# Optimization experiments

Measured on AMD Instinct MI355X. Metric: run time of the kernel, lower is better.

The kernel has to match this reference:

```python
import math
import numpy as np
import jax
import jax.numpy as jnp
from jax import lax

D_MODEL = 1024
BATCH = 2
SEQ = 8192
DEPTH = 2

CTX_LEN = 256
GRID_W = 64
N_EVEN = (DEPTH + 1) // 2
N_ODD = DEPTH // 2

SSD_HEADS = 16
SSD_HEAD_DIM = 64
SSD_WIDTH = SSD_HEADS * SSD_HEAD_DIM
SSD_GROUPS = 2
SSD_STATE = 128
SSD_CHUNK = 128
CONV_K = 5
CONV_CH = SSD_WIDTH + 2 * SSD_GROUPS * SSD_STATE

GLA_HEADS = 4
GLA_KEY_DIM = 128
GLA_VAL_DIM = 256
GLA_K = GLA_HEADS * GLA_KEY_DIM
GLA_V = GLA_HEADS * GLA_VAL_DIM
GLA_RANK = 16
GLA_GATE_NORMALIZER = 16.0
GLA_CHUNK = 64

E_SPLITS = (SSD_WIDTH, CONV_CH, 2 * SSD_HEADS, GLA_K, GLA_K, GLA_V, GLA_V, 2 * GLA_RANK)
E_IN = SSD_WIDTH + CONV_CH + 2 * SSD_HEADS + 2 * GLA_K + 2 * GLA_V + 2 * GLA_RANK
E_MIX = SSD_WIDTH + GLA_V

ATT_HEADS = 16
ATT_KV_HEADS = 4
ATT_GROUP = ATT_HEADS // ATT_KV_HEADS
ATT_HEAD_DIM = 128
ATT_W = ATT_HEADS * ATT_HEAD_DIM
ATT_KV_W = ATT_KV_HEADS * ATT_HEAD_DIM
WINDOW = 128
ATT_BLOCK = 128
ROPE_BASE = 10000.0
ROPE_FREQS = ATT_HEAD_DIM // 4
O_IN = 2 * ATT_KV_W + 2 * ATT_W
NORM_EPS = 1e-6


def rms_norm(t, g):
    tf = t.astype(jnp.float32)
    y = tf * lax.rsqrt(jnp.mean(tf * tf, axis=-1, keepdims=True) + NORM_EPS)
    return (y * g.astype(jnp.float32)).astype(t.dtype)


def split_cols(t, sizes):
    idx = np.cumsum(np.array(sizes))[:-1].tolist()
    return jnp.split(t, idx, axis=-1)


def _flip(t):
    return jnp.flip(t, axis=1)


def adaln(cvec, w, b):
    mod = (jnp.dot(jax.nn.silu(cvec), w) + b)[:, None, :]
    return jnp.split(mod, 3, axis=-1)


def centered_dwconv(t, w, b):
    half = (w.shape[0] - 1) // 2
    out = lax.conv_general_dilated(t, w.astype(t.dtype)[:, None, :], window_strides=(1,), padding=[(half, half)],
                                   dimension_numbers=('NWC', 'WIO', 'NWC'), feature_group_count=t.shape[-1])
    return out + b.astype(t.dtype)


def ssd_scan(xs, dt, a, bm, cm, init):
    bsz, seq, _, hd = xs.shape
    T = SSD_CHUNK
    nc = seq // T
    G, R, N = SSD_GROUPS, SSD_HEADS // SSD_GROUPS, SSD_STATE
    xdt = (xs * dt[..., None]).reshape(bsz, nc, T, G, R, hd)
    cs = jnp.cumsum((dt * a).reshape(bsz, nc, T, G, R), axis=2)
    bm = bm.reshape(bsz, nc, T, G, N)
    cm = cm.reshape(bsz, nc, T, G, N)
    incl = jnp.tril(jnp.ones((T, T), bool))[:, :, None, None]
    seg = jnp.exp(jnp.where(incl, cs[:, :, :, None] - cs[:, :, None, :], -jnp.inf))
    cb = jnp.einsum('bcign,bcjgn->bcijg', cm, bm)
    y_diag = jnp.einsum('bcijg,bcijgr,bcjgrp->bcigrp', cb, seg, xdt)
    u = jnp.einsum('bctgn,bctgr,bctgrp->bcgrpn', bm, jnp.exp(cs[:, :, -1:] - cs), xdt)
    chunk_decay = jnp.exp(cs[:, :, -1])

    def step(state, inp):
        d, uc = inp
        return d[..., None, None] * state + uc, state

    final, starts = lax.scan(step, init, (jnp.moveaxis(chunk_decay, 1, 0), jnp.moveaxis(u, 1, 0)))
    starts = jnp.moveaxis(starts, 0, 1)
    y_off = jnp.einsum('bcign,bcigr,bcgrpn->bcigrp', cm, jnp.exp(cs), starts)
    return (y_diag + y_off).reshape(bsz, seq, SSD_HEADS, hd), final


def ssd_mixer(z, xbc, dt_raw, conv_w, conv_b, dt_bias, a_log, d_skip, norm_g, init):
    bsz, seq, _ = z.shape
    xbc = jax.nn.silu(centered_dwconv(xbc, conv_w, conv_b))
    xs, bm, cm = split_cols(xbc, (SSD_WIDTH, SSD_GROUPS * SSD_STATE, SSD_GROUPS * SSD_STATE))
    xs = xs.reshape(bsz, seq, SSD_HEADS, SSD_HEAD_DIM)
    bm = bm.reshape(bsz, seq, SSD_GROUPS, SSD_STATE)
    cm = cm.reshape(bsz, seq, SSD_GROUPS, SSD_STATE)
    dt = jax.nn.softplus(dt_raw.reshape(bsz, seq, 2, SSD_HEADS) + dt_bias.astype(jnp.float32))
    a = -jnp.exp(a_log.astype(jnp.float32))
    y_f, fin_f = ssd_scan(xs, dt[:, :, 0], a[0], bm, cm, init[0])
    y_b, fin_b = ssd_scan(_flip(xs), _flip(dt[:, :, 1]), a[1], _flip(bm), _flip(cm), init[1])
    y = y_f + _flip(y_b) + d_skip.astype(jnp.float32)[:, None] * xs
    gsz = SSD_WIDTH // SSD_GROUPS
    y = y.reshape(bsz, seq, SSD_GROUPS, gsz) * jax.nn.silu(z).reshape(bsz, seq, SSD_GROUPS, gsz)
    y = rms_norm(y, norm_g.reshape(SSD_GROUPS, gsz))
    return y.reshape(bsz, seq, SSD_WIDTH), (fin_f, fin_b)


def gla_scan(q, k, v, lg, init):
    bsz, seq, nh, dk = q.shape
    dv = v.shape[-1]
    T = GLA_CHUNK
    nc = seq // T
    q = q.reshape(bsz, nc, T, nh, dk) * (dk ** -0.5)
    k = k.reshape(bsz, nc, T, nh, dk)
    v = v.reshape(bsz, nc, T, nh, dv)
    cs = jnp.cumsum(lg.reshape(bsz, nc, T, nh, dk), axis=2)
    q_dec = q * jnp.exp(cs)
    att = jnp.einsum('bcihd,bcjhd->bchij', q_dec, k * jnp.exp(-cs))
    att = jnp.where(jnp.tril(jnp.ones((T, T), bool)), att, 0.0)
    o_intra = jnp.einsum('bchij,bcjhe->bcihe', att, v)
    u = jnp.einsum('bcthd,bcthe->bchde', k * jnp.exp(cs[:, :, -1:] - cs), v)
    chunk_decay = jnp.exp(cs[:, :, -1])

    def step(state, inp):
        d, uc = inp
        return d[..., None] * state + uc, state

    final, starts = lax.scan(step, init, (jnp.moveaxis(chunk_decay, 1, 0), jnp.moveaxis(u, 1, 0)))
    starts = jnp.moveaxis(starts, 0, 1)
    o_inter = jnp.einsum('bcthd,bchde->bcthe', q_dec, starts)
    return (o_intra + o_inter).reshape(bsz, seq, nh, dv), final


def gla_mixer(q, k, v, g, g_lr, gate_w, gate_b, norm_g, init):
    bsz, seq, _ = q.shape
    lr = g_lr.reshape(bsz, seq, 2, GLA_RANK)
    logits = jnp.einsum('bldr,drk->bldk', lr, gate_w.astype(jnp.float32)) + gate_b.astype(jnp.float32)
    lg = (jax.nn.log_sigmoid(logits) / GLA_GATE_NORMALIZER).reshape(bsz, seq, 2, GLA_HEADS, GLA_KEY_DIM)
    qh = q.reshape(bsz, seq, GLA_HEADS, GLA_KEY_DIM)
    kh = k.reshape(bsz, seq, GLA_HEADS, GLA_KEY_DIM)
    vh = v.reshape(bsz, seq, GLA_HEADS, GLA_VAL_DIM)
    o_f, fin_f = gla_scan(qh, kh, vh, lg[:, :, 0], init[0])
    o_b, fin_b = gla_scan(_flip(qh), _flip(kh), _flip(vh), _flip(lg[:, :, 1]), init[1])
    o = rms_norm(o_f + _flip(o_b), norm_g.reshape(GLA_HEADS, GLA_VAL_DIM)).reshape(bsz, seq, GLA_V)
    return o * jax.nn.silu(g), (fin_f, fin_b)


def even_layer(x, xc, c, c_ctx, norm_g, mod_w, mod_b, w_in, conv_w, conv_b, dt_bias, a_log, d_skip,
               ssd_norm, gla_gate_w, gla_gate_b, gla_norm, w_out, update_ctx):
    f32 = jnp.float32

    def branch_inputs(stream, cvec):
        shift, scale, gate = adaln(cvec, mod_w, mod_b)
        h = rms_norm(stream, norm_g) * (1 + scale) + shift
        return [p.astype(f32) for p in split_cols(jnp.dot(h, w_in), E_SPLITS)], gate

    def mixers(parts, ssd_init, gla_init):
        z, xbc, dt_raw, q, k, v, g, g_lr = parts
        y_ssd, ssd_fin = ssd_mixer(z, xbc, dt_raw, conv_w, conv_b, dt_bias, a_log, d_skip, ssd_norm, ssd_init)
        y_gla, gla_fin = gla_mixer(q, k, v, g, g_lr, gla_gate_w, gla_gate_b, gla_norm, gla_init)
        return jnp.concatenate([y_ssd, y_gla], axis=-1), ssd_fin, gla_fin

    bsz = x.shape[0]
    ssd0 = jnp.zeros((bsz, SSD_GROUPS, SSD_HEADS // SSD_GROUPS, SSD_HEAD_DIM, SSD_STATE), f32)
    gla0 = jnp.zeros((bsz, GLA_HEADS, GLA_KEY_DIM, GLA_VAL_DIM), f32)
    ctx_parts, ctx_gate = branch_inputs(xc, c_ctx[None])
    y_c, ssd_fin, gla_fin = mixers(ctx_parts, (ssd0, ssd0), (gla0, gla0))
    lat_parts, lat_gate = branch_inputs(x, c)
    y, _, _ = mixers(lat_parts, ssd_fin, gla_fin)
    x = x + (lat_gate * jnp.dot(y, w_out)).astype(x.dtype)
    if update_ctx:
        xc = xc + (ctx_gate * jnp.dot(y_c, w_out)).astype(xc.dtype)
    return x, xc


def axial_rope_tables(seq):
    rows = seq // GRID_W
    row = jnp.repeat(jnp.arange(rows, dtype=jnp.float32), GRID_W)
    col = jnp.tile(jnp.arange(GRID_W, dtype=jnp.float32), rows)
    inv = 1.0 / (ROPE_BASE ** (jnp.arange(ROPE_FREQS, dtype=jnp.float32) / ROPE_FREQS))
    ang = jnp.stack([row[:, None] * inv, col[:, None] * inv], axis=1)
    return jnp.cos(ang), jnp.sin(ang)


def apply_axial_rope(t, cos, sin):
    bsz, seq, nh, dh = t.shape
    t = t.reshape(bsz, seq, nh, 2, 2, ROPE_FREQS)
    t1, t2 = t[..., 0, :], t[..., 1, :]
    cs = cos[None, :, None]
    sn = sin[None, :, None]
    return jnp.stack([t1 * cs - t2 * sn, t2 * cs + t1 * sn], axis=-2).reshape(bsz, seq, nh, dh)


def _heads(t, n):
    return t.reshape(t.shape[0], t.shape[1], n, ATT_HEAD_DIM)


def band_blocks(t, nb):
    tp = jnp.pad(t, ((0, 0), (ATT_BLOCK, ATT_BLOCK), (0, 0), (0, 0)))
    tp = tp.reshape(t.shape[0], nb + 2, ATT_BLOCK, t.shape[2], t.shape[3])
    return jnp.concatenate([tp[:, :-2], tp[:, 1:-1], tp[:, 2:]], axis=2)


def band_mask(nb, seq):
    qpos = jnp.arange(nb)[:, None] * ATT_BLOCK + jnp.arange(ATT_BLOCK)[None]
    kpos = (jnp.arange(nb)[:, None] - 1) * ATT_BLOCK + jnp.arange(3 * ATT_BLOCK)[None]
    inside = (kpos >= 0) & (kpos < seq)
    return (jnp.abs(qpos[:, :, None] - kpos[:, None, :]) <= WINDOW) & inside[:, None, :]


def attend_with_sink(qb, key_sets, sink):
    scores = []
    for k, _, mask in key_sets:
        spec = 'bnqhgd,bnkhd->bnhgqk' if k.ndim == 5 else 'bnqhgd,bkhd->bnhgqk'
        s = jnp.einsum(spec, qb, k)
        if mask is not None:
            s = jnp.where(mask[None, :, None, None], s, -jnp.inf)
        scores.append(s)
    sink_l = sink.reshape(ATT_KV_HEADS, ATT_GROUP)[None, None, :, :, None, None]
    m = sink_l
    for s in scores:
        m = jnp.maximum(m, jnp.max(s, axis=-1, keepdims=True))
    denom = jnp.exp(sink_l - m)[..., 0]
    out = 0.0
    for s, (_, v, _) in zip(scores, key_sets):
        p = jnp.exp(s - m)
        denom = denom + jnp.sum(p, axis=-1)
        spec = 'bnhgqk,bnkhd->bnqhgd' if v.ndim == 5 else 'bnhgqk,bkhd->bnqhgd'
        out = out + jnp.einsum(spec, p, v)
    return out / jnp.moveaxis(denom, -1, 2)[..., None]


def odd_layer(x, xc, c, c_ctx, norm_g, mod_w, mod_b, w_in, q_norm, k_norm, sink, w_out, update_ctx):
    f32 = jnp.float32
    bsz, seq, _ = x.shape
    n_ctx = xc.shape[1]
    scale = ATT_HEAD_DIM ** -0.5
    sink = sink.astype(f32)
    c_shift, c_scale, c_gate = adaln(c_ctx[None], mod_w, mod_b)
    hc = rms_norm(xc, norm_g) * (1 + c_scale) + c_shift
    k_c, v_c = split_cols(jnp.dot(hc, w_in[:, :2 * ATT_KV_W]), (ATT_KV_W, ATT_KV_W))
    k_c = rms_norm(_heads(k_c, ATT_KV_HEADS), k_norm).astype(f32)
    v_c = _heads(v_c, ATT_KV_HEADS).astype(f32)
    shift, mscale, gate = adaln(c, mod_w, mod_b)
    h = rms_norm(x, norm_g) * (1 + mscale) + shift
    k, v, q, g = split_cols(jnp.dot(h, w_in), (ATT_KV_W, ATT_KV_W, ATT_W, ATT_W))
    cos, sin = axial_rope_tables(seq)
    q = apply_axial_rope(rms_norm(_heads(q, ATT_HEADS), q_norm).astype(f32), cos, sin)
    k = apply_axial_rope(rms_norm(_heads(k, ATT_KV_HEADS), k_norm).astype(f32), cos, sin)
    v = _heads(v, ATT_KV_HEADS).astype(f32)
    nb = seq // ATT_BLOCK
    qb = (q * scale).reshape(bsz, nb, ATT_BLOCK, ATT_KV_HEADS, ATT_GROUP, ATT_HEAD_DIM)
    o = attend_with_sink(qb, [(band_blocks(k, nb), band_blocks(v, nb), band_mask(nb, seq)), (k_c, v_c, None)], sink)
    o = o.reshape(bsz, seq, ATT_W) * jax.nn.silu(g.astype(f32))
    x = x + (gate * jnp.dot(o, w_out)).astype(x.dtype)
    if update_ctx:
        q_c, g_c = split_cols(jnp.dot(hc, w_in[:, 2 * ATT_KV_W:]), (ATT_W, ATT_W))
        q_c = rms_norm(_heads(q_c, ATT_HEADS), q_norm).astype(f32) * scale
        o_c = attend_with_sink(q_c.reshape(bsz, 1, n_ctx, ATT_KV_HEADS, ATT_GROUP, ATT_HEAD_DIM), [(k_c, v_c, None)], sink)
        o_c = o_c.reshape(bsz, n_ctx, ATT_W) * jax.nn.silu(g_c.astype(f32))
        xc = xc + (c_gate * jnp.dot(o_c, w_out)).astype(xc.dtype)
    return x, xc


def setup_inputs(seed: int = 0) -> dict:
    key = jax.random.key(seed)
    keys = list(jax.random.split(key, 32))
    f32 = jnp.float32

    def normal(shape, s):
        return jax.random.normal(keys.pop(), shape, f32) * s

    def gain(shape):
        return 1.0 + normal(shape, 0.02)

    E, O, D = N_EVEN, N_ODD, D_MODEL
    dt0 = jnp.exp(jax.random.uniform(keys.pop(), (E, 2, SSD_HEADS), f32, math.log(1e-3), math.log(1e-1)))
    a_log = jnp.log(jax.random.uniform(keys.pop(), (E, 2, SSD_HEADS), f32, 1.0, 16.0))
    return {
        'x': normal((BATCH, SEQ, D), 1.0),
        'c': normal((BATCH, D), 1.0),
        'ctx': normal((BATCH, CTX_LEN, D), 1.0),
        'c_ctx': normal((D,), 1.0),
        'e_norm': gain((E, D)),
        'e_mod_w': normal((E, D, 3 * D), 0.5 * D ** -0.5),
        'e_mod_b': normal((E, 3 * D), 0.02),
        'e_w_in': normal((E, D, E_IN), D ** -0.5),
        'e_conv_w': normal((E, CONV_K, CONV_CH), CONV_K ** -0.5),
        'e_conv_b': normal((E, CONV_CH), 0.02),
        'e_dt_bias': dt0 + jnp.log(-jnp.expm1(-dt0)),
        'e_a_log': a_log,
        'e_d_skip': gain((E, SSD_HEADS)),
        'e_ssd_norm': gain((E, SSD_WIDTH)),
        'e_gla_gate_w': normal((E, 2, GLA_RANK, GLA_K), GLA_RANK ** -0.5),
        'e_gla_gate_b': normal((E, 2, GLA_K), 0.1),
        'e_gla_norm': gain((E, GLA_V)),
        'e_w_out': normal((E, E_MIX, D), E_MIX ** -0.5),
        'o_norm': gain((O, D)),
        'o_mod_w': normal((O, D, 3 * D), 0.5 * D ** -0.5),
        'o_mod_b': normal((O, 3 * D), 0.02),
        'o_w_in': normal((O, D, O_IN), D ** -0.5),
        'o_q_norm': gain((O, ATT_HEAD_DIM)),
        'o_k_norm': gain((O, ATT_HEAD_DIM)),
        'o_sink': normal((O, ATT_HEADS), 0.5),
        'o_w_out': normal((O, ATT_W, D), ATT_W ** -0.5),
    }


def reference(x, c, ctx, c_ctx, e_norm, e_mod_w, e_mod_b, e_w_in, e_conv_w, e_conv_b, e_dt_bias, e_a_log,
              e_d_skip, e_ssd_norm, e_gla_gate_w, e_gla_gate_b, e_gla_norm, e_w_out, o_norm, o_mod_w, o_mod_b,
              o_w_in, o_q_norm, o_k_norm, o_sink, o_w_out):
    xc = ctx
    for i in range(DEPTH):
        update_ctx = i < DEPTH - 1
        j = i // 2
        if i % 2 == 0:
            x, xc = even_layer(x, xc, c, c_ctx, e_norm[j], e_mod_w[j], e_mod_b[j], e_w_in[j], e_conv_w[j],
                               e_conv_b[j], e_dt_bias[j], e_a_log[j], e_d_skip[j], e_ssd_norm[j],
                               e_gla_gate_w[j], e_gla_gate_b[j], e_gla_norm[j], e_w_out[j], update_ctx)
        else:
            x, xc = odd_layer(x, xc, c, c_ctx, o_norm[j], o_mod_w[j], o_mod_b[j], o_w_in[j], o_q_norm[j],
                              o_k_norm[j], o_sink[j], o_w_out[j], update_ctx)
    return x
```

## Files before the change

### kernel.hip

```cpp
#include <hip/hip_runtime.h>
#include <hip/hip_cooperative_groups.h>
#include <stdint.h>
#include <math.h>
#include <cstdio>
namespace cg = cooperative_groups;
#ifndef PROBE_SKIP
#define PROBE_SKIP 0
#endif
#ifndef PROBE_MASK
#define PROBE_MASK 0u
#endif

typedef unsigned short bf16_t;
#define DEV __device__ __forceinline__

DEV float bf2f(bf16_t v) { return __uint_as_float(((unsigned)v) << 16); }
typedef float f32x2_t __attribute__((ext_vector_type(2))); typedef __bf16 bf16x2_t __attribute__((ext_vector_type(2)));
DEV unsigned pk2(float lo, float hi) { const f32x2_t v = {lo, hi}; const bf16x2_t b = __builtin_convertvector(v, bf16x2_t); return __builtin_bit_cast(unsigned, b); }
DEV bf16_t f2bf(float f) { return (bf16_t)(pk2(f, 0.f) & 0xffffu); }
DEV float fexp(float x) { return __builtin_amdgcn_exp2f(x * 1.4426950408889634f); }
DEV float siluf(float x) { return x / (1.f + fexp(-x)); }
DEV float silu_fast(float x) { return x * __builtin_amdgcn_rcpf(1.f + fexp(-x)); }
DEV float softplusf(float x) { return x > 20.f ? x : log1pf(fexp(x)); }
DEV float logsigmoidf(float x) { return fminf(x, 0.f) - log1pf(fexp(-fabsf(x))); }

constexpr int D = 1024, NB = 2, SEQ = 8192, CTXL = 256;
constexpr int ML = NB * SEQ;
constexpr int MC = NB * CTXL;
constexpr int MA = ML + MC;
constexpr int NCH = MA / 128;
constexpr int E_IN = 5696, O_IN = 5120, E_INP = 5888;
constexpr float EPS = 1e-6f;

constexpr size_t MiB = 1u << 20;
constexpr int CW_CSQ = 8192;
constexpr size_t WS_CTL = 0;
constexpr size_t WS_SSQ1 = 64 * 1024;
constexpr size_t WS_CB = 160 * 1024;
constexpr size_t WS_MOD = 1 * MiB;
constexpr size_t WS_ROPE = 1 * MiB + 128 * 1024;
constexpr size_t WS_SDEC = 1 * MiB + 256 * 1024;
constexpr size_t WS_GDEC = 1 * MiB + 384 * 1024;
constexpr size_t WS_W1T = 2 * MiB;
constexpr size_t WS_W2T = 14 * MiB;
constexpr size_t WS_W3T = 18 * MiB;
constexpr size_t WS_W4T = 28 * MiB;
constexpr size_t WS_Y0 = 32 * MiB;
constexpr size_t WS_Q0 = 98 * MiB;
constexpr size_t WS_K0 = WS_Q0 + 16 * MiB + 512 * 1024;
constexpr size_t WS_V0 = 131 * MiB;
constexpr size_t WS_DTLR = 164 * MiB;
constexpr size_t WS_XC1 = 168 * MiB + 512 * 1024;
constexpr size_t WS_XBC = 171 * MiB;
constexpr size_t WS_STATE = 171 * MiB;
constexpr size_t WS_TAIL = 237 * MiB;
constexpr size_t WS_H1 = 98 * MiB;
constexpr size_t WS_K1 = 131 * MiB;
constexpr size_t WS_V1 = 147 * MiB + 512 * 1024;
constexpr size_t WS_Q1 = 32 * MiB;
constexpr size_t WS_G1 = 171 * MiB;

DEV int row_vec(int row) { return row < ML ? (row / SEQ) : 2; }

namespace pg8 {
constexpr int O_IN_ = 5120;
#define PG8_LAS __attribute__((address_space(3)))
typedef unsigned short bf16_t;
typedef short bf16x8 __attribute__((ext_vector_type(8)));
typedef float f32x4 __attribute__((ext_vector_type(4)));
typedef unsigned u32x4 __attribute__((ext_vector_type(4)));
constexpr int BM = 256, BK = 64, HALF = 128, HTB = HALF * BK * 2  , STAGE_BYTES = 8 * HTB, NXCD = 8, WGM = 8;

__host__ __device__ __forceinline__ int lds_byte(int r, int c) { const int st = (r >> 4) * 2 + (c >> 5), rr = r & 15, cc = c & 31, ob = rr * 64 + cc * 2; return st * 1024 + (ob ^ (((ob >> 9) & 1) << 5)); }
__host__ __device__ __forceinline__ void stage_rc(int b, int& R, int& C) { const int st = b / 1024, sb = b % 1024, swz = sb ^ (((sb >> 9) & 1) << 5); R = (st >> 1) * 16 + swz / 64; C = (st & 1) * 32 + (swz % 64) / 2; }
__host__ __device__ __forceinline__ int perm32(int rho) { const int n = rho >> 4, i = rho & 15; return 8 * (i >> 2) + 4 * n + (i & 3); }

struct Unit { int pm, pn; };
struct Gemm { const bf16_t* A; const bf16_t* Bt; int M, N, K; };

struct StaticOrder {
    int nM, nN, nwg, G, c;
    __host__ __device__ __forceinline__ void init(int M, int N, int G_, int c_) { nM = M / BM; nN = N / BM; nwg = nM * nN; G = G_; c = c_; }
    __host__ __device__ __forceinline__ bool next(int i, Unit& u) const {
        const long L = (long)i * G + c; if (L >= nwg) return false;
        int wgid = (int)L; { const int q = nwg / NXCD, r = nwg % NXCD, xcd = wgid % NXCD, off = wgid / NXCD; wgid = (xcd < r ? xcd * (q + 1) : r * (q + 1) + (xcd - r) * q) + off; }
        const int nig = WGM * nN, gid = wgid / nig, fm = gid * WGM, gsz = (nM - fm) < WGM ? (nM - fm) : WGM;
        u.pm = fm + ((wgid % nig) % gsz); u.pn = (wgid % nig) / gsz; return true;
    }
    __device__ __forceinline__ void a_ready(const Unit&) const {}
    __device__ __forceinline__ void done(const Unit&) const {}
};
__device__ __forceinline__ unsigned cvt_pk_bf16(float lo, float hi) { unsigned r; asm volatile("v_cvt_pk_bf16_f32 %0, %1, %2" : "=v"(r) : "v"(lo), "v"(hi)); return r; }
__device__ __forceinline__ float silu_e(float x) { return x * __builtin_amdgcn_rcpf(1.f + fexp(-x)); }

__device__ __forceinline__ void store_unit_bf16(const f32x4 (&acc)[2][2][4][2], bf16_t* base, int ld, int colt, bool act, const Unit& u, int wr, int wc, int fr, int fq) {
    const int row0 = u.pm * BM + wr * 64 + fr; const int col0 = colt + wc * 32 + 8 * fq;
#pragma unroll
    for (int ai = 0; ai < 2; ++ai)
#pragma unroll
        for (int m = 0; m < 4; ++m) { bf16_t* rowp = base + (size_t)(row0 + ai * HALF + m * 16) * ld + col0;
#pragma unroll
            for (int bj = 0; bj < 2; ++bj) { f32x4 v0 = acc[ai][bj][m][0], v1 = acc[ai][bj][m][1];
                if (act) { v0 = (f32x4){silu_e(v0[0]), silu_e(v0[1]), silu_e(v0[2]), silu_e(v0[3])}; v1 = (f32x4){silu_e(v1[0]), silu_e(v1[1]), silu_e(v1[2]), silu_e(v1[3])}; }
                u32x4 w; w.x = cvt_pk_bf16(v0[0], v0[1]); w.y = cvt_pk_bf16(v0[2], v0[3]); w.z = cvt_pk_bf16(v1[0], v1[1]); w.w = cvt_pk_bf16(v1[2], v1[3]);
                *(u32x4*)(rowp + bj * HALF) = w; } }
}
struct EpiProj0 {
    static constexpr bool PERM = true, AFTER_DRAIN = false;
    bf16_t *Y0, *XBC, *Q0, *K0, *V0; float* DTLR;
    __device__ __forceinline__ void operator()(const f32x4 (&acc)[2][2][4][2], const Unit& u, int wr, int wc, int fr, int fq) const {
        const int pn = u.pn;
        if (pn == 22) {
            if (wc < 2) { const int row0 = u.pm * BM + wr * 64 + fr;
#pragma unroll
                for (int ai = 0; ai < 2; ++ai)
#pragma unroll
                    for (int m = 0; m < 4; ++m) { float* rp = DTLR + (size_t)(row0 + ai * HALF + m * 16) * 64 + wc * 32 + 8 * fq; *(f32x4*)rp = acc[ai][0][m][0]; *(f32x4*)(rp + 4) = acc[ai][0][m][1]; } }
            return;
        }
        bf16_t* base; int ld, colt; bool act = false;
        if (pn < 8) { base = Y0; ld = 2048; colt = pn * 256; act = true; }
        else if (pn < 14) { base = XBC; ld = 1536; colt = (pn - 8) * 256; }
        else if (pn < 16) { base = Q0; ld = 512; colt = (pn - 14) * 256; }
        else if (pn < 18) { base = K0; ld = 512; colt = (pn - 16) * 256; }
        else { base = V0; ld = 1024; colt = (pn - 18) * 256; }
        store_unit_bf16(acc, base, ld, colt, act, u, wr, wc, fr, fq);
    }
};
struct EpiProj1 {
    static constexpr bool PERM = true, AFTER_DRAIN = false;
    bf16_t *K1, *V1, *Q1, *G1; const float *qn, *kn, *rope; PG8_LAS float* part; const float *ssq1, *cb;
    __device__ __forceinline__ void operator()(const f32x4 (&acc_)[2][2][4][2], const Unit& u, int wr, int wc, int fr, int fq) const {
        const int pn = u.pn; bf16_t* base; int ld, colt; bool act = false;
        f32x4 acc[2][2][4][2];
        { const float* cbp = cb + ((u.pm * BM) / 8192) * O_IN_ + pn * BM + wc * 32 + 8 * fq; f32x4 cbv[2][2];
#pragma unroll
          for (int bj = 0; bj < 2; ++bj)
#pragma unroll
              for (int n = 0; n < 2; ++n) cbv[bj][n] = *(const f32x4*)(cbp + bj * HALF + 4 * n);
#pragma unroll
          for (int ai = 0; ai < 2; ++ai)
#pragma unroll
              for (int m = 0; m < 4; ++m) { const float rs_ = __builtin_amdgcn_rsqf(ssq1[u.pm * BM + ai * HALF + wr * 64 + m * 16 + fr] * (1.f / 1024.f) + 1e-6f);
#pragma unroll
                  for (int bj = 0; bj < 2; ++bj)
#pragma unroll
                      for (int n = 0; n < 2; ++n) acc[ai][bj][m][n] = acc_[ai][bj][m][n] * rs_ + cbv[bj][n]; } }
        if (pn < 2) { base = K1; ld = 512; colt = pn * 256; }
        else if (pn < 4) { base = V1; ld = 512; colt = (pn - 2) * 256; }
        else if (pn < 12) { base = Q1; ld = 2048; colt = (pn - 4) * 256; }
        else { base = G1; ld = 2048; colt = (pn - 12) * 256; act = true; }
        const bool isk = pn < 2, isq = pn >= 4 && pn < 12;
        if (!(isk || isq)) { store_unit_bf16(acc, base, ld, colt, act, u, wr, wc, fr, fq); return; }
#pragma unroll
        for (int ai = 0; ai < 2; ++ai)
#pragma unroll
            for (int m = 0; m < 4; ++m)
#pragma unroll
                for (int bj = 0; bj < 2; ++bj) { const f32x4 x0 = acc[ai][bj][m][0], x1 = acc[ai][bj][m][1];
                    float s = (x0[0] * x0[0] + x0[1] * x0[1]) + (x0[2] * x0[2] + x0[3] * x0[3]) + (x1[0] * x1[0] + x1[1] * x1[1]) + (x1[2] * x1[2] + x1[3] * x1[3]);
                    s += __shfl_xor(s, 16); s += __shfl_xor(s, 32);
                    if (fq == 0) part[(ai * HALF + wr * 64 + m * 16 + fr) * 8 + bj * 4 + wc] = s; }
        asm volatile("s_waitcnt lgkmcnt(0)" ::: "memory"); __builtin_amdgcn_s_barrier(); asm volatile("" ::: "memory");
        const int a = wc >> 1, f0 = 16 * (wc & 1) + 4 * fq;
        const float* gn = (isq ? qn : kn) + a * 64 + f0;
        const f32x4 g0 = *(const f32x4*)gn, g1 = *(const f32x4*)(gn + 32);
        const float osc = isq ? 0.08838834764831845f * 1.4426950408889634f : 1.f;
        const int col0 = colt + wc * 32 + 8 * fq;
        f32x4 w_[2][2][4][2];
#pragma unroll
        for (int ai = 0; ai < 2; ++ai)
#pragma unroll
            for (int bj = 0; bj < 2; ++bj)
#pragma unroll
                for (int m = 0; m < 4; ++m) { w_[ai][bj][m][0] = acc[ai][bj][m][0]; w_[ai][bj][m][1] = acc[ai][bj][m][1]; }
#pragma unroll 1
        for (int m = 0; m < 4; ++m) {
#pragma unroll
            for (int ai = 0; ai < 2; ++ai) { const int rowl = ai * HALF + wr * 64 + m * 16 + fr, row = u.pm * BM + rowl, t = row & 8191, pos = a ? (t & 63) : (t >> 6);
                const f32x4 cs = *(const f32x4*)(rope + pos * 32 + f0), sn = *(const f32x4*)(rope + 4096 + pos * 32 + f0);
                bf16_t* rowp = base + (size_t)row * ld + col0;
#pragma unroll
                for (int bj = 0; bj < 2; ++bj) { const f32x4 p4 = *(const PG8_LAS f32x4*)(part + rowl * 8 + bj * 4);
                    const float rstd = __builtin_amdgcn_rsqf(((p4[0] + p4[1]) + (p4[2] + p4[3])) * (1.f / 128.f) + 1e-6f) * osc;
                    const f32x4 t1 = w_[ai][bj][0][0] * g0 * rstd, t2 = w_[ai][bj][0][1] * g1 * rstd;
                    const f32x4 o1 = t1 * cs - t2 * sn, o2 = t2 * cs + t1 * sn;
                    u32x4 w; w.x = cvt_pk_bf16(o1[0], o1[1]); w.y = cvt_pk_bf16(o1[2], o1[3]); w.z = cvt_pk_bf16(o2[0], o2[1]); w.w = cvt_pk_bf16(o2[2], o2[3]);
                    *(u32x4*)(rowp + bj * HALF) = w; } }
#pragma unroll
            for (int ai = 0; ai < 2; ++ai)
#pragma unroll
                for (int bj = 0; bj < 2; ++bj)
#pragma unroll
                    for (int n = 0; n < 2; ++n) { w_[ai][bj][0][n] = w_[ai][bj][1][n]; w_[ai][bj][1][n] = w_[ai][bj][2][n]; w_[ai][bj][2][n] = w_[ai][bj][3][n]; }
        }
    }
};
struct EpiResid {
    static constexpr bool PERM = false, AFTER_DRAIN = false;
    const float* res; float* out; const float* mod; bool do_store;
    __device__ __forceinline__ void operator()(const f32x4 (&acc)[2][2][4][2], const Unit& u, int wr, int wc, int fr, int fq) const {
        const int b = (u.pm * BM) / 8192; const float* gate = mod + b * 3072 + 2048;
        const int col0 = u.pn * BM + wc * 32 + 4 * fq;
        f32x4 gv[2][2];
#pragma unroll
        for (int bj = 0; bj < 2; ++bj)
#pragma unroll
            for (int n = 0; n < 2; ++n) gv[bj][n] = *(const f32x4*)(gate + col0 + bj * HALF + n * 16);
#pragma unroll
        for (int ai = 0; ai < 2; ++ai)
#pragma unroll
            for (int m = 0; m < 4; ++m) { const size_t off = (size_t)(u.pm * BM + ai * HALF + wr * 64 + m * 16 + fr) * 1024 + col0;
#pragma unroll
                for (int bj = 0; bj < 2; ++bj)
#pragma unroll
                    for (int n = 0; n < 2; ++n) { const f32x4 r = *(const f32x4*)(res + off + bj * HALF + n * 16); const f32x4 ov_ = r + gv[bj][n] * acc[ai][bj][m][n]; if (do_store) *(f32x4*)(out + off + bj * HALF + n * 16) = ov_; } }
    }
};
struct EpiResidH {
    static constexpr bool PERM = true, AFTER_DRAIN = false;
    const float* res; float* out; const float* mod0; const float* g1; const float* mod1; bf16_t* H; float* ssq1;
    __device__ __forceinline__ void operator()(const f32x4 (&acc)[2][2][4][2], const Unit& u, int wr, int wc, int fr, int fq) const {
        const int b = (u.pm * BM) / 8192; const float* gate = mod0 + b * 3072 + 2048; const float* sc1 = mod1 + b * 3072 + 1024;
        const int col0 = u.pn * BM + wc * 32 + 8 * fq;
        f32x4 gv[2][2], gs[2][2];
#pragma unroll
        for (int bj = 0; bj < 2; ++bj)
#pragma unroll
            for (int n = 0; n < 2; ++n) { const int c = col0 + bj * HALF + 4 * n; gv[bj][n] = *(const f32x4*)(gate + c); gs[bj][n] = *(const f32x4*)(g1 + c) * (*(const f32x4*)(sc1 + c) + 1.f); }
#pragma unroll
        for (int ai = 0; ai < 2; ++ai)
#pragma unroll
            for (int m = 0; m < 4; ++m) { const int row = u.pm * BM + ai * HALF + wr * 64 + m * 16 + fr; const size_t off = (size_t)row * 1024 + col0; float ss = 0.f;
#pragma unroll
                for (int bj = 0; bj < 2; ++bj) { const f32x4 x0 = *(const f32x4*)(res + off + bj * HALF) + gv[bj][0] * acc[ai][bj][m][0], x1 = *(const f32x4*)(res + off + bj * HALF + 4) + gv[bj][1] * acc[ai][bj][m][1];
                    *(f32x4*)(out + off + bj * HALF) = x0; *(f32x4*)(out + off + bj * HALF + 4) = x1;
                    ss += (x0[0] * x0[0] + x0[1] * x0[1]) + (x0[2] * x0[2] + x0[3] * x0[3]) + (x1[0] * x1[0] + x1[1] * x1[1]) + (x1[2] * x1[2] + x1[3] * x1[3]);
                    const f32x4 h0 = x0 * gs[bj][0], h1 = x1 * gs[bj][1];
                    u32x4 w; w.x = cvt_pk_bf16(h0[0], h0[1]); w.y = cvt_pk_bf16(h0[2], h0[3]); w.z = cvt_pk_bf16(h1[0], h1[1]); w.w = cvt_pk_bf16(h1[2], h1[3]);
                    *(u32x4*)(H + off + bj * HALF) = w; }
                ss += __shfl_xor(ss, 16); ss += __shfl_xor(ss, 32);
                if (fq == 0) atomicAdd(ssq1 + row, ss); }
    }
};
template <class Epi, class Sched, bool ALIGN_EPI = false, bool SP2 = false, bool RS = false>
__device__ __forceinline__ void gemm_phase(PG8_LAS unsigned char* lds, const Gemm g, const Sched& S, const Epi& E, const PG8_LAS float* rs = nullptr) {
    const int tid = threadIdx.x, wid = __builtin_amdgcn_readfirstlane(tid >> 6), lane = tid & 63, wr = wid >> 2, wc = wid & 3, fr = lane & 15, fq = lane >> 4;
    const int K = g.K, nt = K / BK;
    unsigned voffA[2], voffB[2];
#pragma unroll
    for (int i = 0; i < 2; ++i) { int R, C; stage_rc(tid * 16 + i * 8192, R, C); const int Rb = Epi::PERM ? ((R & ~31) + perm32(R & 31)) : R;
        voffA[i] = (unsigned)(R * K + C) * 2u; voffB[i] = (unsigned)(Rb * K + C) * 2u; }
    const size_t kstep = (size_t)(BK * 2);
    const size_t hstep = (size_t)HALF * K * 2;
    const size_t tstep = 2 * hstep;
    const unsigned ldsw = (unsigned)wid * 1024u;
    const int aoff = lds_byte(wr * 64 + fr, fq * 8), boff = lds_byte(wc * 32 + fr, fq * 8);
#define PG8_SA(b, h) (((b) * 2 + (h)) * HTB)
#define PG8_SB(b, h) ((4 + (b) * 2 + (h)) * HTB)
#define PG8_STAGE(bufoff, gbase, voff) do { _Pragma("unroll") for (int _i = 0; _i < 2; ++_i) \
        __builtin_amdgcn_global_load_lds((const unsigned*)((const char*)(gbase) + (voff)[_i]), (PG8_LAS unsigned*)(lds + (bufoff) + ldsw + _i * 8192), 16, 0, 0); } while (0)
#define PG8_LDA(dst, b, h) do { _Pragma("unroll") for (int m = 0; m < 4; ++m) _Pragma("unroll") for (int k = 0; k < 2; ++k) dst[m][k] = *(const PG8_LAS bf16x8*)(lds + PG8_SA(b, h) + aoff + m * 2048 + k * 1024); } while (0)
#define PG8_LDB(dst, b, h) do { _Pragma("unroll") for (int n = 0; n < 2; ++n) _Pragma("unroll") for (int k = 0; k < 2; ++k) dst[n][k] = *(const PG8_LAS bf16x8*)(lds + PG8_SB(b, h) + boff + n * 2048 + k * 1024); } while (0)
#define PG8_MMA(ai, bj, At, Bt) do { __builtin_amdgcn_s_setprio(1); _Pragma("unroll") for (int m = 0; m < 4; ++m) _Pragma("unroll") for (int n = 0; n < 2; ++n) _Pragma("unroll") for (int k = 0; k < 2; ++k) \
        acc[ai][bj][m][n] = __builtin_amdgcn_mfma_f32_16x16x32_bf16(Bt[n][k], At[m][k], acc[ai][bj][m][n], 0, 0, 0); __builtin_amdgcn_s_setprio(0); } while (0)
#define PG8_WAIT_V(n) asm volatile("s_waitcnt vmcnt(" #n ")" ::: "memory")
#define PG8_WAIT_L(n) asm volatile("s_waitcnt lgkmcnt(" #n ")" ::: "memory")
#define PG8_BAR __builtin_amdgcn_s_barrier()
#define PG8_SCHED __builtin_amdgcn_sched_barrier(0)
    Unit cur, nxt; int ui = 0;
    if (!S.next(0, cur)) return;
    f32x4 acc[2][2][4][2];
#pragma unroll
    for (int a = 0; a < 2; ++a)
#pragma unroll
        for (int b = 0; b < 2; ++b)
#pragma unroll
            for (int m = 0; m < 4; ++m)
#pragma unroll
                for (int n = 0; n < 2; ++n) acc[a][b][m][n] = (f32x4){0.f, 0.f, 0.f, 0.f};
    bf16x8 At[4][2], B0[2][2], B1[2][2];
    const char* cA = (const char*)g.A + (size_t)cur.pm * tstep; const char* cB = (const char*)g.Bt + (size_t)cur.pn * tstep;
    S.a_ready(cur);
    if constexpr (SP2) {
        PG8_STAGE(PG8_SB(0, 0), cB, voffB); PG8_STAGE(PG8_SB(0, 1), cB + hstep, voffB); PG8_STAGE(PG8_SA(0, 0), cA, voffA); PG8_STAGE(PG8_SA(0, 1), cA + hstep, voffA);
        if (wr == 1) PG8_BAR;
        PG8_WAIT_V(2); PG8_BAR;
        PG8_STAGE(PG8_SB(1, 0), cB + kstep, voffB); PG8_STAGE(PG8_SA(1, 0), cA + kstep, voffA); PG8_STAGE(PG8_SB(1, 1), cB + hstep + kstep, voffB);
        PG8_WAIT_V(6); PG8_BAR;
    } else {
        PG8_STAGE(PG8_SB(0, 0), cB, voffB); PG8_STAGE(PG8_SA(0, 0), cA, voffA); PG8_STAGE(PG8_SB(0, 1), cB + hstep, voffB); PG8_STAGE(PG8_SA(0, 1), cA + hstep, voffA);
        if (wr == 1) PG8_BAR;
        PG8_WAIT_V(4); PG8_BAR;
        PG8_STAGE(PG8_SB(1, 0), cB + kstep, voffB); PG8_STAGE(PG8_SA(1, 0), cA + kstep, voffA); PG8_STAGE(PG8_SB(1, 1), cB + hstep + kstep, voffB);
        PG8_WAIT_V(6); PG8_BAR;
    }
    for (;;) {
        const bool has_next = S.next(ui + 1, nxt);
        const char* nA = has_next ? (const char*)g.A + (size_t)nxt.pm * tstep : cA; const char* nB = has_next ? (const char*)g.Bt + (size_t)nxt.pn * tstep : cB;
        for (int t = 0; t < nt; t += 2) {
            if constexpr (RS) { if (t == 8 || t == 16) { const int sel = (t == 16);
#pragma unroll
                for (int ai = 0; ai < 2; ++ai)
#pragma unroll
                    for (int m = 0; m < 4; ++m) { const float sc = rs[(ai * HALF + wr * 64 + m * 16 + fr) * 2 + sel];
#pragma unroll
                        for (int bj = 0; bj < 2; ++bj)
#pragma unroll
                            for (int n = 0; n < 2; ++n) acc[ai][bj][m][n] = acc[ai][bj][m][n] * sc; } } }
            const bool last = (t == nt - 2);
            const char* a1 = cA + (size_t)(t + 1) * kstep;
            const char* a2 = last ? nA : cA + (size_t)(t + 2) * kstep; const char* b2 = last ? nB : cB + (size_t)(t + 2) * kstep;
            const char* a3 = a2 + kstep; const char* b3 = b2 + kstep;
            if (last && has_next) S.a_ready(nxt);
            if constexpr (SP2) {
            PG8_LDB(B0, 0, 0); PG8_LDB(B1, 0, 1); PG8_SCHED; PG8_LDA(At, 0, 0); PG8_STAGE(PG8_SA(1, 1), a1 + hstep, voffA);
            PG8_WAIT_V(8); PG8_WAIT_L(0); PG8_BAR; PG8_MMA(0, 0, At, B0); PG8_MMA(0, 1, At, B1); PG8_BAR; PG8_SCHED;
            PG8_LDA(At, 0, 1); PG8_STAGE(PG8_SB(0, 0), b2, voffB); PG8_STAGE(PG8_SB(0, 1), b2 + hstep, voffB); PG8_STAGE(PG8_SA(0, 0), a2, voffA);
            PG8_WAIT_V(8); PG8_WAIT_L(0); PG8_BAR; PG8_MMA(1, 0, At, B0); PG8_MMA(1, 1, At, B1); PG8_BAR; PG8_SCHED;
            PG8_LDB(B0, 1, 0); PG8_LDB(B1, 1, 1); PG8_SCHED; PG8_LDA(At, 1, 0); PG8_STAGE(PG8_SA(0, 1), a2 + hstep, voffA);
            PG8_WAIT_V(8); PG8_WAIT_L(0); PG8_BAR; PG8_MMA(0, 0, At, B0); PG8_MMA(0, 1, At, B1); PG8_BAR; PG8_SCHED;
            PG8_LDA(At, 1, 1); PG8_STAGE(PG8_SB(1, 0), b3, voffB); PG8_STAGE(PG8_SB(1, 1), b3 + hstep, voffB); PG8_STAGE(PG8_SA(1, 0), a3, voffA);
            PG8_WAIT_V(8); PG8_WAIT_L(0); PG8_BAR; PG8_MMA(1, 0, At, B0); PG8_MMA(1, 1, At, B1); PG8_BAR; PG8_SCHED;
            } else {
            PG8_LDB(B0, 0, 0); PG8_SCHED; PG8_LDA(At, 0, 0); PG8_STAGE(PG8_SA(1, 1), a1 + hstep, voffA);
            PG8_WAIT_L(8); PG8_BAR; PG8_WAIT_L(0); PG8_MMA(0, 0, At, B0); PG8_BAR; PG8_SCHED;
            PG8_LDB(B1, 0, 1); PG8_STAGE(PG8_SB(0, 0), b2, voffB);
            PG8_BAR; PG8_WAIT_L(0); PG8_MMA(0, 1, At, B1); PG8_BAR;
            PG8_LDA(At, 0, 1); PG8_STAGE(PG8_SA(0, 0), a2, voffA);
            PG8_BAR; PG8_WAIT_L(0); PG8_MMA(1, 0, At, B0); PG8_BAR; PG8_SCHED;
            PG8_STAGE(PG8_SB(0, 1), b2 + hstep, voffB);
            PG8_WAIT_V(6); PG8_BAR; PG8_MMA(1, 1, At, B1); PG8_BAR;
            PG8_LDB(B0, 1, 0); PG8_SCHED; PG8_LDA(At, 1, 0); PG8_STAGE(PG8_SA(0, 1), a2 + hstep, voffA);
            PG8_WAIT_L(8); PG8_BAR; PG8_WAIT_L(0); PG8_MMA(0, 0, At, B0); PG8_BAR; PG8_SCHED;
            PG8_LDB(B1, 1, 1); PG8_STAGE(PG8_SB(1, 0), b3, voffB);
            PG8_BAR; PG8_WAIT_L(0); PG8_MMA(0, 1, At, B1); PG8_BAR;
            PG8_LDA(At, 1, 1); PG8_STAGE(PG8_SA(1, 0), a3, voffA);
            PG8_BAR; PG8_WAIT_L(0); PG8_MMA(1, 0, At, B0); PG8_BAR; PG8_SCHED;
            PG8_STAGE(PG8_SB(1, 1), b3 + hstep, voffB);
            PG8_WAIT_V(6); PG8_BAR; PG8_MMA(1, 1, At, B1); PG8_BAR;
            }
        }
        if constexpr (ALIGN_EPI) { if (wr == 0) PG8_BAR; }
        if constexpr (!Epi::AFTER_DRAIN) { E(acc, cur, wr, wc, fr, fq); S.done(cur); }
        if (!has_next) break;
#pragma unroll
        for (int a = 0; a < 2; ++a)
#pragma unroll
            for (int b = 0; b < 2; ++b)
#pragma unroll
                for (int m = 0; m < 4; ++m)
#pragma unroll
                    for (int n = 0; n < 2; ++n) acc[a][b][m][n] = (f32x4){0.f, 0.f, 0.f, 0.f};
        cur = nxt; cA = nA; cB = nB; ++ui;
        if constexpr (ALIGN_EPI) { if (wr == 1) PG8_BAR; }
    }
    PG8_WAIT_V(0);
    if constexpr (!ALIGN_EPI) { if (wr == 0) PG8_BAR; }
    PG8_BAR;
    if constexpr (Epi::AFTER_DRAIN) { E.fused(acc, cur, wr, wc, fr, fq, lds, wid, lane); S.done(cur); }
#undef PG8_SA
#undef PG8_SB
#undef PG8_STAGE
#undef PG8_LDA
#undef PG8_LDB
#undef PG8_MMA
#undef PG8_WAIT_V
#undef PG8_WAIT_L
#undef PG8_BAR
#undef PG8_SCHED
}
}
#define LAS __attribute__((address_space(3)))
typedef unsigned v4u __attribute__((ext_vector_type(4)));
typedef float f32x4 __attribute__((ext_vector_type(4)));
typedef short bf16x8 __attribute__((ext_vector_type(8)));
#define LDS_WAIT() asm volatile("s_waitcnt lgkmcnt(0)" ::: "memory")
constexpr int NWAVES = 8;
constexpr int LDS_BYTES = 147456;
constexpr int MISC_OFF = 147456 - 128;

struct Params { const float* in[26]; float* out; unsigned char* ws; int ph_lo, ph_hi, rep, pad; };

DEV int virt_block() { const int G = (int)gridDim.x, b = (int)blockIdx.x; return (G % 8 == 0) ? (b % 8) * (G / 8) + b / 8 : b; }
DEV float wave_sum(float v) {
#pragma unroll
  for (int o = 1; o < 64; o <<= 1) v += __shfl_xor(v, o);
  return v;
}

DEV int w1_dest_row(int n) {
  if (n < 1024) return n;
  if (n < 2560) return 2048 + (n - 1024);
  if (n < 2592) return 5632 + (n - 2560);
  if (n < 3104) return 3584 + (n - 2592);
  if (n < 3616) return 4096 + (n - 3104);
  if (n < 4640) return 4608 + (n - 3616);
  if (n < 5664) return 1024 + (n - 4640);
  return n;
}
DEV int qk_pos(int d) { const int a = d >> 6, s = (d >> 5) & 1, f = d & 31; return 32 * (2 * a + (f >> 4)) + 8 * ((f >> 2) & 3) + 4 * s + (f & 3); }
DEV void transpose_item(const float* W, int K, int N, int k0, int n0, bf16_t* WT, int drow0, LAS float* scr, int lane, int headbase = -1, const float* kscale = nullptr, const float* shv = nullptr, float* cb = nullptr) {
#pragma unroll 8
  for (int i = 0; i < 32; ++i) { const int kk = 2 * i + (lane >> 5); scr[kk * 33 + (lane & 31)] = W[(size_t)(k0 + kk) * N + n0 + (lane & 31)]; }
  LDS_WAIT(); asm volatile("" ::: "memory");
  if (cb) {
    const int nn = lane & 31, hf = lane >> 5; float s0 = 0.f, s1 = 0.f, s2 = 0.f;
#pragma unroll 8
    for (int i = 0; i < 32; ++i) { const float w = scr[(hf * 32 + i) * 33 + nn]; const int k = k0 + hf * 32 + i; s0 += shv[k] * w; s1 += shv[3072 + k] * w; s2 += shv[6144 + k] * w; }
    s0 += __shfl_xor(s0, 32); s1 += __shfl_xor(s1, 32); s2 += __shfl_xor(s2, 32);
    if (hf == 0) { const int drow = headbase >= 0 ? headbase + qk_pos((n0 & 127) + nn) : drow0 + nn; atomicAdd(cb + drow, s0); atomicAdd(cb + N + drow, s1); atomicAdd(cb + 2 * N + drow, s2); } }
  const int c = lane & 7;
#pragma unroll
  for (int j = 0; j < 4; ++j) { const int n = (lane >> 3) + 8 * j; const LAS float* s = scr + (8 * c) * 33 + n;
    f32x4 k0s = {1.f, 1.f, 1.f, 1.f}, k1s = k0s; if (kscale) { k0s = *(const f32x4*)(kscale + k0 + 8 * c); k1s = *(const f32x4*)(kscale + k0 + 8 * c + 4); }
    v4u o; o.x = pk2(s[0 * 33] * k0s.x, s[1 * 33] * k0s.y); o.y = pk2(s[2 * 33] * k0s.z, s[3 * 33] * k0s.w); o.z = pk2(s[4 * 33] * k1s.x, s[5 * 33] * k1s.y); o.w = pk2(s[6 * 33] * k1s.z, s[7 * 33] * k1s.w);
    const int drow = headbase >= 0 ? headbase + qk_pos((n0 & 127) + n) : drow0 + n;
    *(v4u*)(WT + (size_t)drow * K + k0 + 8 * c) = o; }
  LDS_WAIT(); asm volatile("" ::: "memory");
}
DEV void prologue_phase(const Params& p, LAS unsigned char* lds) {
  const int tid = threadIdx.x, lane = tid & 63, wave = tid >> 6;
  unsigned char* ws = p.ws;
  float* MOD = (float*)(ws + WS_MOD);
  {
    LAS float* sc = (LAS float*)lds;
    LAS float* part = (LAS float*)(lds + 12288);
    for (int i = tid; i < 3072; i += 512) { const int v = i >> 10, k = i & 1023; const float cv = v < 2 ? p.in[1][v * 1024 + k] : p.in[3][k]; sc[i] = siluf(cv); }
    __syncthreads();
    for (int task = blockIdx.x; task < 192; task += gridDim.x) {
      const int l = task / 96, n0 = (task % 96) * 32; const float* w = l ? p.in[19] : p.in[5]; const float* bb = l ? p.in[20] : p.in[6];
      const int col = tid & 31, ks = tid >> 5;
      float a0 = 0.f, a1 = 0.f, a2 = 0.f;
#pragma unroll 16
      for (int k = ks * 64; k < ks * 64 + 64; ++k) { const float wv = w[(size_t)k * 3072 + n0 + col]; a0 += sc[k] * wv; a1 += sc[1024 + k] * wv; a2 += sc[2048 + k] * wv; }
      part[(ks * 3 + 0) * 32 + col] = a0; part[(ks * 3 + 1) * 32 + col] = a1; part[(ks * 3 + 2) * 32 + col] = a2;
      __syncthreads();
      if (tid < 96) { const int v = tid >> 5; float s = bb[n0 + col];
#pragma unroll
        for (int q = 0; q < 16; ++q) s += part[(q * 3 + v) * 32 + col];
        MOD[(l * 3 + v) * 3072 + n0 + col] = s; }
      __syncthreads();
    }
  }
  if (blockIdx.x == gridDim.x - 1) { float* rope = (float*)(ws + WS_ROPE);
    for (int idx = tid; idx < 4096; idx += 512) { const int pos = idx >> 5, f = idx & 31; const float inv = 1.0f / powf(10000.f, (float)f / 32.f); const float ang = (float)pos * inv; rope[idx] = cosf(ang); rope[4096 + idx] = sinf(ang); } }
  { v4u* z = (v4u*)(ws + WS_W1T + (size_t)E_IN * 1024 * 2); const v4u zero = {0u, 0u, 0u, 0u};
    for (int i = blockIdx.x * 512 + tid; i < (E_INP - E_IN) * 1024 * 2 / 16; i += gridDim.x * 512) z[i] = zero; }
  __syncthreads();
  {
    LAS float* scr = (LAS float*)(lds + wave * 16384);
    const int gw = blockIdx.x * NWAVES + wave, NGW = gridDim.x * NWAVES;
    constexpr int I1 = 16 * 178;
    for (int it = gw; it < I1; it += NGW) { const int kb = it / 178, nb = it % 178; transpose_item(p.in[7], 1024, E_IN, 64 * kb, 32 * nb, (bf16_t*)(ws + WS_W1T), w1_dest_row(32 * nb), scr, lane); }
  }
}
DEV void late_weights(const Params& p, LAS unsigned char* lds, int vblock, int nvblocks) {
  const int lane = threadIdx.x & 63, wave = threadIdx.x >> 6; unsigned char* ws = p.ws;
  LAS float* scr = (LAS float*)(lds + wave * 16384);
  constexpr int I2 = 32 * 32, I3 = 16 * 160, I4 = 32 * 32;
  for (int it = vblock * NWAVES + wave; it < I2 + I3 + I4; it += nvblocks * NWAVES) {
    int r = it;
    if (r < I2) { const int kb = r / 32, nb = r % 32; transpose_item(p.in[17], 2048, 1024, 64 * kb, 32 * nb, (bf16_t*)(ws + WS_W2T), 32 * nb, scr, lane, -1, kb < 16 ? p.in[13] : nullptr); continue; }
    r -= I2;
    if (r < I3) { const int kb = r / 160, nb = r % 160, n0 = 32 * nb; const bool qk = n0 < 512 || (n0 >= 1024 && n0 < 3072);
      transpose_item(p.in[21], 1024, O_IN, 64 * kb, n0, (bf16_t*)(ws + WS_W3T), n0, scr, lane, qk ? (n0 & ~127) : -1, nullptr, (const float*)(ws + WS_MOD) + 3 * 3072, (float*)(ws + WS_CB)); continue; } r -= I3;
    { const int kb = r / 32, nb = r % 32; transpose_item(p.in[25], 2048, 1024, 64 * kb, 32 * nb, (bf16_t*)(ws + WS_W4T), 32 * nb, scr, lane); }
  }
}
DEV void prep_phase(const float* xlat, const float* xctx, const float* g, const float* mod, bf16_t* H) {
  const int lane = threadIdx.x & 63, wave = threadIdx.x >> 6, NW = gridDim.x * NWAVES;
  for (int row = blockIdx.x * NWAVES + wave; row < MA; row += 2 * NW) {
    const int row2 = row + NW; const bool has2 = row2 < MA;
    const float* s0 = row < ML ? xlat + (size_t)row * D : xctx + (size_t)(row - ML) * D;
    const float* s1 = has2 ? (row2 < ML ? xlat + (size_t)row2 * D : xctx + (size_t)(row2 - ML) * D) : s0;
    f32x4 v0[4], v1[4]; float ss0 = 0.f, ss1 = 0.f;
#pragma unroll
    for (int j = 0; j < 4; ++j) { v0[j] = *(const f32x4*)(s0 + 4 * lane + 256 * j); v1[j] = *(const f32x4*)(s1 + 4 * lane + 256 * j); }
#pragma unroll
    for (int j = 0; j < 4; ++j) { ss0 += (v0[j].x * v0[j].x + v0[j].y * v0[j].y) + (v0[j].z * v0[j].z + v0[j].w * v0[j].w); ss1 += (v1[j].x * v1[j].x + v1[j].y * v1[j].y) + (v1[j].z * v1[j].z + v1[j].w * v1[j].w); }
#pragma unroll
    for (int o = 1; o < 64; o <<= 1) { ss0 += __shfl_xor(ss0, o); ss1 += __shfl_xor(ss1, o); }
    const float r0 = rsqrtf(ss0 * (1.f / D) + EPS), r1 = rsqrtf(ss1 * (1.f / D) + EPS);
    const float* m0 = mod + row_vec(row) * 3072; const float* m1 = mod + row_vec(has2 ? row2 : row) * 3072;
#pragma unroll
    for (int j = 0; j < 4; ++j) { const int k = 4 * lane + 256 * j; const f32x4 gg = *(const f32x4*)(g + k);
      { const f32x4 sc = *(const f32x4*)(m0 + 1024 + k), sh = *(const f32x4*)(m0 + k); const f32x4 o = v0[j] * r0 * gg * (sc + 1.f) + sh;
        *(unsigned long long*)(H + (size_t)row * D + k) = (unsigned long long)pk2(o.x, o.y) | ((unsigned long long)pk2(o.z, o.w) << 32); }
      if (has2) { const f32x4 sc = *(const f32x4*)(m1 + 1024 + k), sh = *(const f32x4*)(m1 + k); const f32x4 o = v1[j] * r1 * gg * (sc + 1.f) + sh;
        *(unsigned long long*)(H + (size_t)row2 * D + k) = (unsigned long long)pk2(o.x, o.y) | ((unsigned long long)pk2(o.z, o.w) << 32); } }
  }
}
template <class F> DEV void small_gemm(const bf16_t* A, int lda, const bf16_t* Bt, int ldb, int K, int Mrows, int Ncols, F f) {
  const int lane = threadIdx.x & 63, wid = threadIdx.x >> 6, mt = wid >> 2, nt = wid & 3, r = lane & 15, q = lane >> 4;
  const int ntn = Ncols / 64, ntasks = (Mrows / 32) * ntn;
  for (int task = blockIdx.x; task < ntasks; task += gridDim.x) {
    const int row0 = (task / ntn) * 32 + mt * 16, col0 = (task % ntn) * 64 + nt * 16;
    const bf16_t* ap = A + (size_t)(row0 + r) * lda + 8 * q; const bf16_t* bp = Bt + (size_t)(col0 + r) * ldb + 8 * q;
    f32x4 acc = {0.f, 0.f, 0.f, 0.f};
#pragma unroll 8
    for (int k = 0; k < K; k += 32) { const bf16x8 a = *(const bf16x8*)(ap + k), b = *(const bf16x8*)(bp + k); acc = __builtin_amdgcn_mfma_f32_16x16x32_bf16(a, b, acc, 0, 0, 0); }
#pragma unroll
    for (int j = 0; j < 4; ++j) f(row0 + q * 4 + j, col0 + r, acc[j]);
  }
}

template <class F> DEV void small_gemm_splitk(const bf16_t* A, int lda, const bf16_t* Bt, int ldb, int K, int Mrows, int Ncols, LAS unsigned char* lds, float* rowsum  , const float* ssq  , F f) {
  const int tid = threadIdx.x, lane = tid & 63, wid = tid >> 6, r = lane & 15, q = lane >> 4;
  LAS float* red = (LAS float*)lds;
  const int ntn = Ncols / 64, ntasks = (Mrows / 32) * ntn, kw = K / 8;
  for (int task = virt_block(); task < ntasks; task += gridDim.x) {
    const int row0 = (task / ntn) * 32, col0 = (task % ntn) * 64;
    asm volatile("s_waitcnt vmcnt(0)" ::: "memory");
    const bf16_t* ap = A + (size_t)(row0 + r) * lda + wid * kw + 8 * q; const bf16_t* bp = Bt + (size_t)(col0 + r) * ldb + wid * kw + 8 * q;
    f32x4 acc[2][4];
#pragma unroll
    for (int mt = 0; mt < 2; ++mt)
#pragma unroll
      for (int nt = 0; nt < 4; ++nt) acc[mt][nt] = (f32x4){0.f, 0.f, 0.f, 0.f};
#pragma unroll 4
    for (int k = 0; k < kw; k += 32) {
      bf16x8 a[2], b[4];
#pragma unroll
      for (int mt = 0; mt < 2; ++mt) a[mt] = *(const bf16x8*)(ap + (size_t)(16 * mt) * lda + k);
#pragma unroll
      for (int nt = 0; nt < 4; ++nt) b[nt] = *(const bf16x8*)(bp + (size_t)(16 * nt) * ldb + k);
#pragma unroll
      for (int mt = 0; mt < 2; ++mt)
#pragma unroll
        for (int nt = 0; nt < 4; ++nt) acc[mt][nt] = __builtin_amdgcn_mfma_f32_16x16x32_bf16(a[mt], b[nt], acc[mt][nt], 0, 0, 0);
    }
    __syncthreads();
#pragma unroll
    for (int mt = 0; mt < 2; ++mt)
#pragma unroll
      for (int nt = 0; nt < 4; ++nt)
#pragma unroll
        for (int j = 0; j < 4; ++j) { const int rl = 16 * mt + 4 * q + j; float sc = 1.f;
          if (ssq && wid < 4) { const float* sp = ssq + ((size_t)(row0 + rl) * 2 + (wid >> 1)) * 2; sc = rsqrtf((sp[0] + sp[1]) * (1.f / 512.f) + EPS); }
          red[wid * 2048 + rl * 64 + 16 * nt + r] = acc[mt][nt][j] * sc; }
    __syncthreads();
#pragma unroll
    for (int o = 0; o < 4; ++o) { const int e = tid + 512 * o; float s = 0.f;
#pragma unroll
      for (int w = 0; w < 8; ++w) s += red[w * 2048 + e];
      float rv = f(row0 + (e >> 6), col0 + (e & 63), s, __shfl_xor(s, 1));
      if (rowsum) { rv = wave_sum(rv); if (lane == 0) atomicAdd(rowsum + row0 + (e >> 6), rv); } }
  }
}

DEV void qknorm_phase(bf16_t* Q1, bf16_t* K1, const float* qn, const float* kn, const float* rope, bool wr) {
  const int lane = threadIdx.x & 63, wave = threadIdx.x >> 6, hl = lane >> 4, d0 = (lane & 15) * 8;
  const float scale = 0.08838834764831845f * 1.4426950408889634f;
  float gq[8], gk[8];
#pragma unroll
  for (int e = 0; e < 8; ++e) { gq[e] = qn[d0 + e] * scale; gk[e] = kn[d0 + e]; }
  const int ax = d0 >> 6, sgn = (d0 >> 5) & 1, f0 = d0 & 31;
  for (int row = blockIdx.x * NWAVES + wave; row < MA; row += gridDim.x * NWAVES) {
    const bool lat = row < ML;
    v4u raw[5];
    raw[0] = *(const v4u*)(K1 + (size_t)row * 512 + hl * 128 + d0);
    if (lat) {
#pragma unroll
      for (int g = 0; g < 4; ++g) raw[1 + g] = *(const v4u*)(Q1 + (size_t)row * 2048 + (g * 4 + hl) * 128 + d0);
    }
    float cs[8], sn[8];
    if (lat) { const int t = row % SEQ, pos = ax ? (t & 63) : (t >> 6);
      const f32x4 c0 = *(const f32x4*)(rope + pos * 32 + f0), c1 = *(const f32x4*)(rope + pos * 32 + f0 + 4), s0 = *(const f32x4*)(rope + 4096 + pos * 32 + f0), s1 = *(const f32x4*)(rope + 4096 + pos * 32 + f0 + 4);
      cs[0] = c0.x; cs[1] = c0.y; cs[2] = c0.z; cs[3] = c0.w; cs[4] = c1.x; cs[5] = c1.y; cs[6] = c1.z; cs[7] = c1.w;
      sn[0] = s0.x; sn[1] = s0.y; sn[2] = s0.z; sn[3] = s0.w; sn[4] = s1.x; sn[5] = s1.y; sn[6] = s1.z; sn[7] = s1.w; }
    const int ng = lat ? 5 : 1;
#pragma unroll
    for (int g = 0; g < 5; ++g) {
      if (g < ng) {
        const v4u rv = raw[g];
        float v[8] = {__uint_as_float(rv.x << 16), __uint_as_float(rv.x & 0xffff0000u), __uint_as_float(rv.y << 16), __uint_as_float(rv.y & 0xffff0000u), __uint_as_float(rv.z << 16), __uint_as_float(rv.z & 0xffff0000u), __uint_as_float(rv.w << 16), __uint_as_float(rv.w & 0xffff0000u)};
        float ss = 0.f;
#pragma unroll
        for (int e = 0; e < 8; ++e) ss += v[e] * v[e];
        ss += __shfl_xor(ss, 1); ss += __shfl_xor(ss, 2); ss += __shfl_xor(ss, 4); ss += __shfl_xor(ss, 8);
        const float rstd = rsqrtf(ss * (1.f / 128.f) + EPS);
#pragma unroll
        for (int e = 0; e < 8; ++e) v[e] *= rstd * (g == 0 ? gk[e] : gq[e]);
        if (lat) {
#pragma unroll
          for (int e = 0; e < 8; ++e) { const float o = __shfl_xor(v[e], 4); v[e] = sgn ? (v[e] * cs[e] + o * sn[e]) : (v[e] * cs[e] - o * sn[e]); }
        }
        v4u ov; ov.x = pk2(v[0], v[1]); ov.y = pk2(v[2], v[3]); ov.z = pk2(v[4], v[5]); ov.w = pk2(v[6], v[7]);
        if (wr) { if (g == 0) *(v4u*)(K1 + (size_t)row * 512 + hl * 128 + d0) = ov; else *(v4u*)(Q1 + (size_t)row * 2048 + ((g - 1) * 4 + hl) * 128 + d0) = ov; }
      }
    }
  }
}
typedef short s16x4 __attribute__((ext_vector_type(4)));
DEV s16x4 tr_read(const LAS bf16_t* p) { return __builtin_bit_cast(s16x4, __builtin_amdgcn_ds_read_tr16_b64_v4i16((LAS s16x4*)p)); }
DEV void attn_phase(bf16_t* Q1, const bf16_t* K1, const bf16_t* V1, const bf16_t* G1, const float* sink, const float* qn, const float* kn, LAS unsigned char* lds, bool wr) {
  constexpr int KP = 136, VP = 144;
  LAS bf16_t* Ks = (LAS bf16_t*)lds;
  LAS bf16_t* Vs = (LAS bf16_t*)(lds + 2 * 64 * KP * 2);
  LAS float* dsc = (LAS float*)(lds + 2 * 64 * KP * 2 + 2 * 64 * VP * 2);
  const int tid = threadIdx.x, lane = tid & 63, wid = tid >> 6, r = lane & 15, Qd = lane >> 4;
  float mb;
  { float a = fmaxf(fabsf(qn[lane]), fabsf(qn[64 + lane])), b = fmaxf(fabsf(kn[lane]), fabsf(kn[64 + lane]));
#pragma unroll
    for (int o = 1; o < 64; o <<= 1) { a = fmaxf(a, __shfl_xor(a, o)); b = fmaxf(b, __shfl_xor(b, o)); }
    mb = a * b * 11.313708498984761f * 1.4426950408889634f; }
  for (int task = virt_block(); task < 1024; task += gridDim.x) {
    const int b = task >> 9, kvh = (task >> 7) & 3, qt = task & 127;
    const int hq = kvh * 4 + (wid >> 1), qoff = (wid & 1) * 32;
    const size_t qrow0 = (size_t)b * SEQ + qt * 64 + qoff;
    bf16x8 qf[2][4];
#pragma unroll
    for (int m = 0; m < 2; ++m)
#pragma unroll
      for (int ks = 0; ks < 4; ++ks) qf[m][ks] = *(const bf16x8*)(Q1 + (qrow0 + 16 * m + r) * 2048 + hq * 128 + ks * 32 + 8 * Qd);
    const int tlo = (2 - qt) > 0 ? (2 - qt) : 0, thi = (129 - qt) < 4 ? (129 - qt) : 4, nband = thi - tlo + 1, ntile = nband + 4;
    const int skey = tid >> 4, sch = tid & 15;
    float gk[8];
    { const int dA = ((sch >> 2) >> 1) * 64 + 16 * ((sch >> 2) & 1) + 4 * (sch & 3); const f32x4 ga = *(const f32x4*)(kn + dA), gb_ = *(const f32x4*)(kn + dA + 32);
      gk[0] = ga.x; gk[1] = ga.y; gk[2] = ga.z; gk[3] = ga.w; gk[4] = gb_.x; gk[5] = gb_.y; gk[6] = gb_.z; gk[7] = gb_.w; }
    v4u kreg[2], vreg[2];
#define TILE_ROW0(i) ((i) < nband ? (size_t)b * SEQ + (size_t)(qt - 2 + tlo + (i)) * 64 : (size_t)ML + b * CTXL + ((i) - nband) * 64)
#define LOAD_TILE(i) do { const size_t r0_ = TILE_ROW0(i); _Pragma("unroll") for (int h_ = 0; h_ < 2; ++h_) { const size_t go_ = (r0_ + skey + 32 * h_) * 512 + kvh * 128 + sch * 8; kreg[h_] = *(const v4u*)(K1 + go_); vreg[h_] = *(const v4u*)(V1 + go_); } } while (0)
#define STORE_TILE(buf, ti) do { const bool ctx_ = (ti) >= nband; _Pragma("unroll") for (int h_ = 0; h_ < 2; ++h_) { v4u kw_ = kreg[h_]; \
      if (ctx_) { float v_[8] = {__uint_as_float(kw_.x << 16), __uint_as_float(kw_.x & 0xffff0000u), __uint_as_float(kw_.y << 16), __uint_as_float(kw_.y & 0xffff0000u), __uint_as_float(kw_.z << 16), __uint_as_float(kw_.z & 0xffff0000u), __uint_as_float(kw_.w << 16), __uint_as_float(kw_.w & 0xffff0000u)}; \
        float ss_ = 0.f; _Pragma("unroll") for (int e_ = 0; e_ < 8; ++e_) ss_ += v_[e_] * v_[e_]; \
        ss_ += __shfl_xor(ss_, 1); ss_ += __shfl_xor(ss_, 2); ss_ += __shfl_xor(ss_, 4); ss_ += __shfl_xor(ss_, 8); \
        const float rs_ = rsqrtf(ss_ * (1.f / 128.f) + EPS); _Pragma("unroll") for (int e_ = 0; e_ < 8; ++e_) v_[e_] *= rs_ * gk[e_]; \
        kw_.x = pk2(v_[0], v_[1]); kw_.y = pk2(v_[2], v_[3]); kw_.z = pk2(v_[4], v_[5]); kw_.w = pk2(v_[6], v_[7]); } \
      *(LAS v4u*)(Ks + (buf) * 64 * KP + (skey + 32 * h_) * KP + sch * 8) = kw_; *(LAS v4u*)(Vs + (buf) * 64 * VP + (skey + 32 * h_) * VP + sch * 8) = vreg[h_]; } } while (0)
    LOAD_TILE(0);
    __syncthreads();
    STORE_TILE(0, 0);
    __syncthreads();
    f32x4 o[2][8];
#pragma unroll
    for (int m = 0; m < 2; ++m)
#pragma unroll
      for (int n = 0; n < 8; ++n) o[m][n] = (f32x4){0.f, 0.f, 0.f, 0.f};
    float lsum[2] = {0.f, 0.f};
    for (int i = 0; i < ntile; ++i) {
      const int buf = i & 1;
      if (i + 1 < ntile) LOAD_TILE(i + 1);
      const int mtype = (i < nband) ? ((tlo + i) == 0 ? 1 : ((tlo + i) == 4 ? 2 : 0)) : 0;
      const LAS bf16_t* Kb = Ks + buf * 64 * KP; const LAS bf16_t* Vb = Vs + buf * 64 * VP;
      f32x4 s[4][2];
#pragma unroll
      for (int t = 0; t < 4; ++t) { s[t][0] = (f32x4){-mb, -mb, -mb, -mb}; s[t][1] = (f32x4){-mb, -mb, -mb, -mb}; }
#pragma unroll
      for (int ks = 0; ks < 4; ++ks)
#pragma unroll
        for (int t = 0; t < 4; ++t) { const bf16x8 kf = *(const LAS bf16x8*)(Kb + (16 * t + r) * KP + ks * 32 + 8 * Qd);
          s[t][0] = __builtin_amdgcn_mfma_f32_16x16x32_bf16(kf, qf[0][ks], s[t][0], 0, 0, 0);
          s[t][1] = __builtin_amdgcn_mfma_f32_16x16x32_bf16(kf, qf[1][ks], s[t][1], 0, 0, 0); }
      bf16x8 pa[2][2];
#pragma unroll
      for (int m = 0; m < 2; ++m) { const int qi = qoff + 16 * m + r;
#pragma unroll
        for (int t = 0; t < 4; ++t) {
          float pv[4];
#pragma unroll
          for (int j = 0; j < 4; ++j) { const int kj = 16 * t + 4 * Qd + j; float pj = __builtin_amdgcn_exp2f(s[t][m][j]);
            if (mtype != 0) { if (mtype == 1) pj = (kj >= qi) ? pj : 0.f; else pj = (kj <= qi) ? pj : 0.f; }
            pv[j] = pj; lsum[m] += pj; }
          const unsigned w0 = pk2(pv[0], pv[1]), w1 = pk2(pv[2], pv[3]);
          pa[m][t >> 1][(t & 1) * 4 + 0] = (short)(w0 & 0xffff); pa[m][t >> 1][(t & 1) * 4 + 1] = (short)(w0 >> 16);
          pa[m][t >> 1][(t & 1) * 4 + 2] = (short)(w1 & 0xffff); pa[m][t >> 1][(t & 1) * 4 + 3] = (short)(w1 >> 16); } }
#pragma unroll
      for (int k2 = 0; k2 < 2; ++k2)
#pragma unroll
        for (int n = 0; n < 8; ++n) {
          const s16x4 lo = tr_read(Vb + (32 * k2 + 4 * Qd + (r >> 2)) * VP + 16 * n + 4 * (r & 3));
          const s16x4 hi = tr_read(Vb + (32 * k2 + 16 + 4 * Qd + (r >> 2)) * VP + 16 * n + 4 * (r & 3));
          const bf16x8 vf = (bf16x8){lo[0], lo[1], lo[2], lo[3], hi[0], hi[1], hi[2], hi[3]};
          o[0][n] = __builtin_amdgcn_mfma_f32_16x16x32_bf16(pa[0][k2], vf, o[0][n], 0, 0, 0);
          o[1][n] = __builtin_amdgcn_mfma_f32_16x16x32_bf16(pa[1][k2], vf, o[1][n], 0, 0, 0); }
      if (i + 1 < ntile) STORE_TILE(buf ^ 1, i + 1);
      __syncthreads();
    }
#undef TILE_ROW0
#undef LOAD_TILE
#undef STORE_TILE
    const float sk = __builtin_amdgcn_exp2f(sink[hq] * 1.4426950408889634f - mb);
#pragma unroll
    for (int m = 0; m < 2; ++m) { float l = lsum[m]; l += __shfl_xor(l, 16); l += __shfl_xor(l, 32); if (Qd == 0) dsc[wid * 32 + 16 * m + r] = 1.f / (l + sk); }
    LDS_WAIT(); asm volatile("" ::: "memory");
    { LAS bf16_t* stg = (LAS bf16_t*)lds + wid * 32 * 136;
#pragma unroll
      for (int m = 0; m < 2; ++m)
#pragma unroll
        for (int j = 0; j < 4; ++j) { const float inv = dsc[wid * 32 + 16 * m + 4 * Qd + j];
#pragma unroll
          for (int n = 0; n < 8; ++n) stg[(16 * m + 4 * Qd + j) * 136 + 16 * n + r] = f2bf(o[m][n][j] * inv); }
      LDS_WAIT(); asm volatile("" ::: "memory");
#pragma unroll
      for (int q = 0; q < 8; ++q) { const int c = lane + 64 * q, rowl = c >> 4, ch = c & 15; const size_t go = (qrow0 + rowl) * 2048 + hq * 128 + ch * 8;
        const v4u ov = *(const LAS v4u*)(stg + rowl * 136 + ch * 8), gv = *(const v4u*)(G1 + go);
        v4u w; w.x = pk2(__uint_as_float(ov.x << 16) * __uint_as_float(gv.x << 16), __uint_as_float(ov.x & 0xffff0000u) * __uint_as_float(gv.x & 0xffff0000u));
        w.y = pk2(__uint_as_float(ov.y << 16) * __uint_as_float(gv.y << 16), __uint_as_float(ov.y & 0xffff0000u) * __uint_as_float(gv.y & 0xffff0000u));
        w.z = pk2(__uint_as_float(ov.z << 16) * __uint_as_float(gv.z << 16), __uint_as_float(ov.z & 0xffff0000u) * __uint_as_float(gv.z & 0xffff0000u));
        w.w = pk2(__uint_as_float(ov.w << 16) * __uint_as_float(gv.w << 16), __uint_as_float(ov.w & 0xffff0000u) * __uint_as_float(gv.w & 0xffff0000u));
        if (wr) *(v4u*)(Q1 + go) = w; }
      LDS_WAIT(); asm volatile("" ::: "memory"); }
  }
}

constexpr size_t DO_SDT = 50 * MiB, DO_SCS = 53 * MiB;
constexpr size_t WS_SSQ = 237 * MiB;
DEV unsigned short bfbits(float f) { return f2bf(f); }
DEV void ssd_prep_phase(const bf16_t* XBC, const float* cw, const float* cb, bf16_t* XC, const float* DTLR, const float* dt_bias, const float* a_log, float* SDT, float* SCS, float* SDEC) {
  const int gtid = blockIdx.x * 512 + threadIdx.x, gth = gridDim.x * 512;
  for (int it = gtid; it < (MA / 32) * 192; it += gth) {
    const int rg = it / 192, c8 = (it % 192) * 8, row0 = rg * 32;
    int t0, len;
    if (row0 < ML) { t0 = row0 % SEQ; len = SEQ; } else { t0 = (row0 - ML) % CTXL; len = CTXL; }
    float w[5][8], bias[8];
#pragma unroll
    for (int k = 0; k < 5; ++k) { const f32x4 w0 = *(const f32x4*)(cw + k * 1536 + c8), w1 = *(const f32x4*)(cw + k * 1536 + c8 + 4);
      w[k][0] = w0.x; w[k][1] = w0.y; w[k][2] = w0.z; w[k][3] = w0.w; w[k][4] = w1.x; w[k][5] = w1.y; w[k][6] = w1.z; w[k][7] = w1.w; }
    { const f32x4 b0 = *(const f32x4*)(cb + c8), b1 = *(const f32x4*)(cb + c8 + 4); bias[0] = b0.x; bias[1] = b0.y; bias[2] = b0.z; bias[3] = b0.w; bias[4] = b1.x; bias[5] = b1.y; bias[6] = b1.z; bias[7] = b1.w; }
    const v4u zero4 = {0u, 0u, 0u, 0u};
    v4u win[4];
#pragma unroll
    for (int q = 0; q < 4; ++q) { const int tt = t0 - 2 + q; win[q] = (tt >= 0 && tt < len) ? *(const v4u*)(XBC + (size_t)(row0 - 2 + q) * 1536 + c8) : zero4; }
#pragma unroll 4
    for (int i = 0; i < 32; ++i) {
      const int tt = t0 + i + 2; const v4u nx = (tt < len) ? *(const v4u*)(XBC + (size_t)(row0 + i + 2) * 1536 + c8) : zero4;
      float acc[8];
#pragma unroll
      for (int e = 0; e < 8; ++e) acc[e] = bias[e];
#define CONV_TAP(k, xv) do { acc[0] += w[k][0] * __uint_as_float((xv).x << 16); acc[1] += w[k][1] * __uint_as_float((xv).x & 0xffff0000u); acc[2] += w[k][2] * __uint_as_float((xv).y << 16); acc[3] += w[k][3] * __uint_as_float((xv).y & 0xffff0000u); \
        acc[4] += w[k][4] * __uint_as_float((xv).z << 16); acc[5] += w[k][5] * __uint_as_float((xv).z & 0xffff0000u); acc[6] += w[k][6] * __uint_as_float((xv).w << 16); acc[7] += w[k][7] * __uint_as_float((xv).w & 0xffff0000u); } while (0)
      CONV_TAP(0, win[0]); CONV_TAP(1, win[1]); CONV_TAP(2, win[2]); CONV_TAP(3, win[3]); CONV_TAP(4, nx);
#undef CONV_TAP
      v4u o; o.x = pk2(silu_fast(acc[0]), silu_fast(acc[1])); o.y = pk2(silu_fast(acc[2]), silu_fast(acc[3])); o.z = pk2(silu_fast(acc[4]), silu_fast(acc[5])); o.w = pk2(silu_fast(acc[6]), silu_fast(acc[7]));
      *(v4u*)(XC + (size_t)(row0 + i) * 1536 + c8) = o;
      win[0] = win[1]; win[1] = win[2]; win[2] = win[3]; win[3] = nx;
    }
  }
  {
    const int lane = threadIdx.x & 63, wave = threadIdx.x >> 6, cl = lane & 7, seg = lane >> 3;
    for (int wt = blockIdx.x * NWAVES + wave; wt < NCH * 4; wt += gridDim.x * NWAVES) {
      const int gc = wt >> 2, col = (wt & 3) * 8 + cl, dir = col >> 4, h = col & 15;
      const float a = -fexp(a_log[col]), bias = dt_bias[col];
      float dtv[16], v[16]; float run = 0.f;
#pragma unroll
      for (int u = 0; u < 16; ++u) { const int s = seg * 16 + u, t = dir ? 127 - s : s; dtv[u] = softplusf(DTLR[((size_t)gc * 128 + t) * 64 + col] + bias); }
#pragma unroll
      for (int u = 0; u < 16; ++u) { run += dtv[u] * a; v[u] = run; }
      float off = 0.f;
#pragma unroll
      for (int sgi = 0; sgi < 7; ++sgi) { const float tot = __shfl(run, cl + 8 * sgi); off += (sgi < seg) ? tot : 0.f; }
#pragma unroll
      for (int u = 0; u < 16; ++u) { const int s = seg * 16 + u, t = dir ? 127 - s : s; const size_t row = (size_t)gc * 128 + t; SDT[row * 32 + col] = dtv[u]; SCS[row * 32 + col] = v[u] + off; }
      if (seg == 7) SDEC[(gc * 16 + h) * 2 + dir] = fexp(run + off);
    }
  }
}
DEV void ssd_u_phase(const bf16_t* XC, const float* SDT, const float* SCS, bf16_t* ST, LAS unsigned char* lds) {
  constexpr int XP = 272, BP = 144;
  LAS bf16_t* Xs = (LAS bf16_t*)lds; LAS bf16_t* Bs = (LAS bf16_t*)(lds + 128 * XP * 2); LAS float* wtab = (LAS float*)(lds + 128 * XP * 2 + 128 * BP * 2);
  const int tid = threadIdx.x, lane = tid & 63, wid = tid >> 6, r = lane & 15, Qd = lane >> 4, hl = wid >> 1, dir = wid & 1;
  for (int task = virt_block(); task < NCH * 4; task += gridDim.x) {
    const int gc = task >> 2, g = (task >> 1) & 1, hh = task & 1; const size_t r0 = (size_t)gc * 128; const int h0 = g * 8 + hh * 4;
    __syncthreads();
#pragma unroll
    for (int i = 0; i < 8; ++i) { const int cid = tid + 512 * i, row = cid >> 5, ch = cid & 31; *(LAS v4u*)(Xs + row * XP + ch * 8) = *(const v4u*)(XC + (r0 + row) * 1536 + h0 * 64 + ch * 8); }
#pragma unroll
    for (int i = 0; i < 4; ++i) { const int cid = tid + 512 * i, row = cid >> 4, ch = cid & 15; *(LAS v4u*)(Bs + row * BP + ch * 8) = *(const v4u*)(XC + (r0 + row) * 1536 + 1024 + g * 128 + ch * 8); }
    if (tid < 256) { const int d_ = tid >> 7, t = tid & 127;
      const f32x4 ce = *(const f32x4*)(SCS + (r0 + (d_ ? 0 : 127)) * 32 + d_ * 16 + h0), ct = *(const f32x4*)(SCS + (r0 + t) * 32 + d_ * 16 + h0), dt = *(const f32x4*)(SDT + (r0 + t) * 32 + d_ * 16 + h0);
      wtab[(0 * 2 + d_) * 128 + t] = fexp(ce.x - ct.x) * dt.x; wtab[(1 * 2 + d_) * 128 + t] = fexp(ce.y - ct.y) * dt.y; wtab[(2 * 2 + d_) * 128 + t] = fexp(ce.z - ct.z) * dt.z; wtab[(3 * 2 + d_) * 128 + t] = fexp(ce.w - ct.w) * dt.w; }
    __syncthreads();
    const LAS float* wt = wtab + wid * 128;
    bf16_t* Sp = ST + ((((size_t)gc * 16 + h0 + hl) * 2 + dir) * 64) * 128;
#pragma unroll 1
    for (int pp = 0; pp < 2; ++pp) {
      f32x4 acc[8][2];
#pragma unroll
      for (int nt = 0; nt < 8; ++nt) { acc[nt][0] = (f32x4){0.f, 0.f, 0.f, 0.f}; acc[nt][1] = (f32x4){0.f, 0.f, 0.f, 0.f}; }
#pragma unroll 1
      for (int k = 0; k < 4; ++k) {
        const f32x4 wlo = *(const LAS f32x4*)(wt + 32 * k + 4 * Qd), whi = *(const LAS f32x4*)(wt + 32 * k + 16 + 4 * Qd);
        bf16x8 xf[2];
#pragma unroll
        for (int pt = 0; pt < 2; ++pt) {
          const s16x4 lo = tr_read(Xs + (32 * k + 4 * Qd + (r >> 2)) * XP + hl * 64 + 32 * pp + 16 * pt + 4 * (r & 3));
          const s16x4 hi = tr_read(Xs + (32 * k + 16 + 4 * Qd + (r >> 2)) * XP + hl * 64 + 32 * pp + 16 * pt + 4 * (r & 3));
          const unsigned w0 = pk2(bf2f((bf16_t)lo[0]) * wlo[0], bf2f((bf16_t)lo[1]) * wlo[1]), w1 = pk2(bf2f((bf16_t)lo[2]) * wlo[2], bf2f((bf16_t)lo[3]) * wlo[3]);
          const unsigned w2 = pk2(bf2f((bf16_t)hi[0]) * whi[0], bf2f((bf16_t)hi[1]) * whi[1]), w3 = pk2(bf2f((bf16_t)hi[2]) * whi[2], bf2f((bf16_t)hi[3]) * whi[3]);
          xf[pt] = (bf16x8){(short)(w0 & 0xffff), (short)(w0 >> 16), (short)(w1 & 0xffff), (short)(w1 >> 16), (short)(w2 & 0xffff), (short)(w2 >> 16), (short)(w3 & 0xffff), (short)(w3 >> 16)};
        }
#pragma unroll
        for (int nt = 0; nt < 8; ++nt) {
          const s16x4 lo = tr_read(Bs + (32 * k + 4 * Qd + (r >> 2)) * BP + 16 * nt + 4 * (r & 3));
          const s16x4 hi = tr_read(Bs + (32 * k + 16 + 4 * Qd + (r >> 2)) * BP + 16 * nt + 4 * (r & 3));
          const bf16x8 bfr = (bf16x8){lo[0], lo[1], lo[2], lo[3], hi[0], hi[1], hi[2], hi[3]};
          acc[nt][0] = __builtin_amdgcn_mfma_f32_16x16x32_bf16(bfr, xf[0], acc[nt][0], 0, 0, 0);
          acc[nt][1] = __builtin_amdgcn_mfma_f32_16x16x32_bf16(bfr, xf[1], acc[nt][1], 0, 0, 0);
        }
      }
#pragma unroll
      for (int nt = 0; nt < 8; ++nt)
#pragma unroll
        for (int pt = 0; pt < 2; ++pt) { const f32x4 v = acc[nt][pt];
          *(unsigned long long*)(Sp + ((((2 * pp + pt) * 4 + (nt >> 1)) * 64 + ((nt & 1) * 2 + (Qd >> 1)) * 16 + r) * 8 + 4 * (Qd & 1))) = (unsigned long long)pk2(v[0], v[1]) | ((unsigned long long)pk2(v[2], v[3]) << 32); }
    }
  }
}
DEV void ssd_scan_phase(bf16_t* ST, const float* SDEC, bool wr) {
  for (int item = blockIdx.x * 512 + threadIdx.x; item < 2 * 16 * 2 * 2048; item += gridDim.x * 512) {
    const int e4 = item & 2047, dir = (item >> 11) & 1, h = (item >> 12) & 15, b = item >> 16;
    float S0 = 0.f, S1 = 0.f, S2 = 0.f, S3 = 0.f;
#define SCAN_GC(s) (!dir ? ((s) < 2 ? 128 + 2 * b + (s) : b * 64 + ((s) - 2)) : ((s) < 2 ? 128 + 2 * b + (1 - (s)) : b * 64 + (65 - (s))))
    for (int s0 = 0; s0 < 66; s0 += 6) {
      unsigned long long u[6]; float dec[6];
#pragma unroll
      for (int q = 0; q < 6; ++q) { const int gc = SCAN_GC(s0 + q); u[q] = *(const unsigned long long*)(ST + (((size_t)gc * 16 + h) * 2 + dir) * 8192 + e4 * 4); dec[q] = SDEC[(gc * 16 + h) * 2 + dir]; }
#pragma unroll
      for (int q = 0; q < 6; ++q) { const int gc = SCAN_GC(s0 + q);
        if (wr) *(unsigned long long*)(ST + (((size_t)gc * 16 + h) * 2 + dir) * 8192 + e4 * 4) = (unsigned long long)pk2(S0, S1) | ((unsigned long long)pk2(S2, S3) << 32);
        const unsigned lo = (unsigned)u[q], hi = (unsigned)(u[q] >> 32);
        S0 = dec[q] * S0 + __uint_as_float(lo << 16); S1 = dec[q] * S1 + __uint_as_float(lo & 0xffff0000u); S2 = dec[q] * S2 + __uint_as_float(hi << 16); S3 = dec[q] * S3 + __uint_as_float(hi & 0xffff0000u); }
    }
#undef SCAN_GC
  }
}
DEV bf16x8 scale_frag(bf16x8 f, float s) {
  bf16x8 o;
#pragma unroll
  for (int e = 0; e < 8; e += 2) { const unsigned w = pk2(bf2f((bf16_t)f[e]) * s, bf2f((bf16_t)f[e + 1]) * s); o[e] = (short)(w & 0xffff); o[e + 1] = (short)(w >> 16); }
  return o;
}
DEV void ssd_y_phase(const bf16_t* XC, const float* SDT, const float* SCS, const bf16_t* ST, const float* d_skip, bf16_t* Y0, float* SSQ, LAS unsigned char* lds, bool wr) {
  constexpr int XP = 272, BP = 136, SP = 72;
  LAS bf16_t* Xs = (LAS bf16_t*)lds; LAS bf16_t* Bs = (LAS bf16_t*)(lds + 128 * XP * 2);
  LAS float* tab = (LAS float*)(lds + 128 * XP * 2 + 128 * BP * 2);
  LAS float* ssq = tab + 4 * 4 * 128;
  LAS bf16_t* stg = (LAS bf16_t*)(ssq + 4 * 128);
  const int tid = threadIdx.x, lane = tid & 63, wid = tid >> 6, r = lane & 15, Qd = lane >> 4, hl = wid >> 1, ih = wid & 1;
  LAS bf16_t* mystg = stg + wid * 16 * SP;
  for (int task = virt_block(); task < NCH * 4; task += gridDim.x) {
    const int gc = task >> 2, g = (task >> 1) & 1, hh = task & 1; const size_t r0 = (size_t)gc * 128; const int h0 = g * 8 + hh * 4, h = h0 + hl;
    bf16x8 cstrip[4], cf[4][4];
#pragma unroll
    for (int ks = 0; ks < 4; ++ks) cstrip[ks] = *(const bf16x8*)(XC + (r0 + 16 * wid + r) * 1536 + 1280 + g * 128 + 32 * ks + 8 * Qd);
#pragma unroll
    for (int m = 0; m < 4; ++m)
#pragma unroll
      for (int ks = 0; ks < 4; ++ks) cf[m][ks] = *(const bf16x8*)(XC + (r0 + 64 * ih + 16 * m + r) * 1536 + 1280 + g * 128 + 32 * ks + 8 * Qd);
    __syncthreads();
#pragma unroll
    for (int i = 0; i < 8; ++i) { const int cid = tid + 512 * i, row = cid >> 5, ch = cid & 31; *(LAS v4u*)(Xs + row * XP + ch * 8) = *(const v4u*)(XC + (r0 + row) * 1536 + h0 * 64 + ch * 8); }
#pragma unroll
    for (int i = 0; i < 4; ++i) { const int cid = tid + 512 * i, row = cid >> 4, ch = cid & 15; *(LAS v4u*)(Bs + row * BP + ch * 8) = *(const v4u*)(XC + (r0 + row) * 1536 + 1024 + g * 128 + ch * 8); }
    { const int which = tid >> 7, t = tid & 127; const f32x4 v = *(const f32x4*)((which < 2 ? SCS : SDT) + (r0 + t) * 32 + (which & 1) * 16 + h0);
      tab[0 * 512 + which * 128 + t] = v.x; tab[1 * 512 + which * 128 + t] = v.y; tab[2 * 512 + which * 128 + t] = v.z; tab[3 * 512 + which * 128 + t] = v.w; }
    __syncthreads();
    {
      f32x4 cb[8];
#pragma unroll
      for (int t = 0; t < 8; ++t) { f32x4 c = {0.f, 0.f, 0.f, 0.f};
#pragma unroll
        for (int ks = 0; ks < 4; ++ks) { const bf16x8 bfr = *(const LAS bf16x8*)(Bs + (16 * t + r) * BP + 32 * ks + 8 * Qd); c = __builtin_amdgcn_mfma_f32_16x16x32_bf16(bfr, cstrip[ks], c, 0, 0, 0); }
        cb[t] = c; }
      __syncthreads();
#pragma unroll
      for (int t = 0; t < 8; ++t) *(LAS unsigned long long*)(Bs + (16 * wid + r) * BP + 16 * t + 4 * Qd) = (unsigned long long)pk2(cb[t][0], cb[t][1]) | ((unsigned long long)pk2(cb[t][2], cb[t][3]) << 32);
      __syncthreads();
    }
    const LAS float* csf = tab + hl * 512; const LAS float* csb = csf + 128; const LAS float* dtf = csf + 256; const LAS float* dtb = csf + 384;
    const float dsk = d_skip[h];
    f32x4 y[4][4];
#pragma unroll
    for (int m = 0; m < 4; ++m)
#pragma unroll
      for (int pt = 0; pt < 4; ++pt) y[m][pt] = (f32x4){0.f, 0.f, 0.f, 0.f};
    if (wr || !(PROBE_SKIP & 1))
#pragma unroll 1
    for (int dir = 0; dir < 2; ++dir) {
      const LAS float* csd = dir ? csb : csf; float sc[4];
#pragma unroll
      for (int m = 0; m < 4; ++m)
#pragma unroll
        for (int ks = 0; ks < 4; ++ks) asm volatile("" : "+v"(cf[m][ks]));
#pragma unroll
      for (int m = 0; m < 4; ++m) sc[m] = fexp(csd[64 * ih + 16 * m + r]);
      const bf16_t* Sp = ST + (((size_t)gc * 16 + h) * 2 + dir) * 8192 + lane * 8;
#pragma unroll
      for (int ks = 0; ks < 4; ++ks) {
        bf16x8 sf[4];
#pragma unroll
        for (int pt = 0; pt < 4; ++pt) sf[pt] = *(const bf16x8*)(Sp + (pt * 4 + ks) * 512);
#pragma unroll
        for (int m = 0; m < 4; ++m) { const bf16x8 a = scale_frag(cf[m][ks], sc[m]);
#pragma unroll
          for (int pt = 0; pt < 4; ++pt) y[m][pt] = __builtin_amdgcn_mfma_f32_16x16x32_bf16(a, sf[pt], y[m][pt], 0, 0, 0);
          __builtin_amdgcn_sched_barrier(0); }
      }
    }
#pragma unroll 1
    for (int m = 0; m < 4; ++m) {
      const int i0 = 64 * ih + 16 * m, i = i0 + r;
      const float cfi = csf[i], cbi = csb[i];
      v4u zpre[2];
#pragma unroll
      for (int q = 0; q < 2; ++q) { const int c = lane + 64 * q; zpre[q] = *(const v4u*)(Y0 + (r0 + i0 + (c >> 3)) * 2048 + h * 64 + (c & 7) * 8); }
      if (wr || !(PROBE_SKIP & 2))
#pragma unroll 1
      for (int k2 = 0; k2 < 4; ++k2) {
        const int j0 = 32 * k2 + 8 * Qd;
        const v4u cbv = *(const LAS v4u*)(Bs + i * BP + j0);
        const float cbe[8] = {__uint_as_float(cbv.x << 16), __uint_as_float(cbv.x & 0xffff0000u), __uint_as_float(cbv.y << 16), __uint_as_float(cbv.y & 0xffff0000u), __uint_as_float(cbv.z << 16), __uint_as_float(cbv.z & 0xffff0000u), __uint_as_float(cbv.w << 16), __uint_as_float(cbv.w & 0xffff0000u)};
        float pv[8];
        const bool dofwd = (32 * k2 <= i0 + 15), dobwd = (32 * k2 + 31 >= i0);
#pragma unroll
        for (int e = 0; e < 8; ++e) pv[e] = (j0 + e == i) ? dsk : 0.f;
        if (dofwd) { const f32x4 a0 = *(const LAS f32x4*)(csf + j0), a1 = *(const LAS f32x4*)(csf + j0 + 4), d0 = *(const LAS f32x4*)(dtf + j0), d1 = *(const LAS f32x4*)(dtf + j0 + 4);
          const float jc[8] = {a0.x, a0.y, a0.z, a0.w, a1.x, a1.y, a1.z, a1.w}; const float jd[8] = {d0.x, d0.y, d0.z, d0.w, d1.x, d1.y, d1.z, d1.w};
#pragma unroll
          for (int e = 0; e < 8; ++e) pv[e] += cbe[e] * fexp(j0 + e <= i ? cfi - jc[e] : -INFINITY) * jd[e]; }
        if (dobwd) { const f32x4 a0 = *(const LAS f32x4*)(csb + j0), a1 = *(const LAS f32x4*)(csb + j0 + 4), d0 = *(const LAS f32x4*)(dtb + j0), d1 = *(const LAS f32x4*)(dtb + j0 + 4);
          const float jc[8] = {a0.x, a0.y, a0.z, a0.w, a1.x, a1.y, a1.z, a1.w}; const float jd[8] = {d0.x, d0.y, d0.z, d0.w, d1.x, d1.y, d1.z, d1.w};
#pragma unroll
          for (int e = 0; e < 8; ++e) pv[e] += cbe[e] * fexp(j0 + e >= i ? cbi - jc[e] : -INFINITY) * jd[e]; }
        const unsigned w0 = pk2(pv[0], pv[1]), w1 = pk2(pv[2], pv[3]), w2 = pk2(pv[4], pv[5]), w3 = pk2(pv[6], pv[7]);
        const bf16x8 pa = (bf16x8){(short)(w0 & 0xffff), (short)(w0 >> 16), (short)(w1 & 0xffff), (short)(w1 >> 16), (short)(w2 & 0xffff), (short)(w2 >> 16), (short)(w3 & 0xffff), (short)(w3 >> 16)};
#pragma unroll
        for (int pt = 0; pt < 4; ++pt) {
          const s16x4 lo = tr_read(Xs + (32 * k2 + 8 * Qd + (r >> 2)) * XP + hl * 64 + 16 * pt + 4 * (r & 3));
          const s16x4 hi = tr_read(Xs + (32 * k2 + 8 * Qd + 4 + (r >> 2)) * XP + hl * 64 + 16 * pt + 4 * (r & 3));
          const bf16x8 xf = (bf16x8){lo[0], lo[1], lo[2], lo[3], hi[0], hi[1], hi[2], hi[3]};
          y[0][pt] = __builtin_amdgcn_mfma_f32_16x16x32_bf16(pa, xf, y[0][pt], 0, 0, 0);
        }
      }
      if (wr || !(PROBE_SKIP & 4)) {
#pragma unroll
      for (int pt = 0; pt < 4; ++pt)
#pragma unroll
        for (int jj = 0; jj < 4; ++jj) mystg[(4 * Qd + jj) * SP + 16 * pt + r] = f2bf(y[0][pt][jj]);
      LDS_WAIT(); asm volatile("" ::: "memory");
#pragma unroll
      for (int q = 0; q < 2; ++q) { const int c = lane + 64 * q, rowl = c >> 3, ch = c & 7; const int il = 64 * ih + 16 * m + rowl;
        const v4u yv = *(const LAS v4u*)(mystg + rowl * SP + ch * 8); bf16_t* zp = Y0 + (r0 + il) * 2048 + h * 64 + ch * 8; const v4u zv = zpre[q];
        const float v0 = __uint_as_float(yv.x << 16) * __uint_as_float(zv.x << 16), v1 = __uint_as_float(yv.x & 0xffff0000u) * __uint_as_float(zv.x & 0xffff0000u);
        const float v2 = __uint_as_float(yv.y << 16) * __uint_as_float(zv.y << 16), v3 = __uint_as_float(yv.y & 0xffff0000u) * __uint_as_float(zv.y & 0xffff0000u);
        const float v4 = __uint_as_float(yv.z << 16) * __uint_as_float(zv.z << 16), v5 = __uint_as_float(yv.z & 0xffff0000u) * __uint_as_float(zv.z & 0xffff0000u);
        const float v6 = __uint_as_float(yv.w << 16) * __uint_as_float(zv.w << 16), v7 = __uint_as_float(yv.w & 0xffff0000u) * __uint_as_float(zv.w & 0xffff0000u);
        float ss = (v0 * v0 + v1 * v1) + (v2 * v2 + v3 * v3) + (v4 * v4 + v5 * v5) + (v6 * v6 + v7 * v7);
        ss += __shfl_xor(ss, 1); ss += __shfl_xor(ss, 2); ss += __shfl_xor(ss, 4);
        v4u ov; ov.x = pk2(v0, v1); ov.y = pk2(v2, v3); ov.z = pk2(v4, v5); ov.w = pk2(v6, v7);
        if (wr) *(v4u*)zp = ov;
        if (ch == 0) ssq[hl * 128 + il] = ss; }
      LDS_WAIT(); asm volatile("" ::: "memory");
      }
#pragma unroll
      for (int pt = 0; pt < 4; ++pt) { y[0][pt] = y[1][pt]; y[1][pt] = y[2][pt]; y[2][pt] = y[3][pt]; }
    }
    __syncthreads();
    if (tid < 128) SSQ[((r0 + tid) * 2 + g) * 2 + hh] = (ssq[tid] + ssq[128 + tid]) + (ssq[256 + tid] + ssq[384 + tid]);
  }
}

typedef _Float16 h16_t;
typedef _Float16 h16x8 __attribute__((ext_vector_type(8)));
DEV const h16_t* gcs_row(const h16_t* wsb, const h16_t* outb, size_t row) {
  return row < 9472 ? (const h16_t*)((const char*)wsb + 237 * MiB + 512 * 1024) + row * 1024 : (row < 13824 ? (const h16_t*)((const char*)outb + 55 * MiB + 512 * 1024) + (row - 9472) * 1024 : (const h16_t*)((const char*)wsb + 2 * MiB) + (row - 13824) * 1024); }
DEV h16_t* gcs_row_w(h16_t* wsb, h16_t* outb, size_t row) { return (h16_t*)gcs_row(wsb, outb, row); }
DEV float logsig_fast(float x) { return fminf(x, 0.f) - 0.6931471805599453f * __builtin_amdgcn_logf(1.f + __builtin_amdgcn_exp2f(-1.4426950408889634f * fabsf(x))); }
DEV void gla_cs_phase(const float* DTLR, const float* gw, const float* gb, h16_t* GCSL, h16_t* GCSC, float* GDEC, LAS unsigned char* lds, unsigned* queue) {
  const int lane = threadIdx.x & 63, wave = threadIdx.x >> 6;
  LAS float* lrs = (LAS float*)(lds + wave * 8192);
  LAS h16_t* tile = (LAS h16_t*)(lds + 65536 + wave * 1024);
  for (;;) {
    unsigned wt_ = 0u; if (lane == 0) wt_ = __hip_atomic_fetch_add(queue, 1u, __ATOMIC_RELAXED, __HIP_MEMORY_SCOPE_AGENT);
    wt_ = (unsigned)__builtin_amdgcn_readfirstlane((int)wt_); if (wt_ >= (unsigned)(NCH * 2 * 8)) break;
    const int wt = (int)wt_;
    const int gc = wt >> 4, dir = (wt >> 3) & 1, k = (wt & 7) * 64 + lane;
#pragma unroll
    for (int q = 0; q < 8; ++q) { const int c = lane + 64 * q, row = c >> 2, part = c & 3;
      *(LAS f32x4*)(lrs + row * 16 + part * 4) = *(const f32x4*)(DTLR + ((size_t)gc * 128 + row) * 64 + 32 + dir * 16 + part * 4); }
    float wv[16];
#pragma unroll
    for (int q = 0; q < 16; ++q) wv[q] = gw[(dir * 16 + q) * 512 + k];
    const float bias = gb[dir * 512 + k];
    LDS_WAIT(); asm volatile("" ::: "memory");
    float run = 0.f;
#pragma unroll 1
    for (int s0 = 0; s0 < 128; s0 += 8) {
      float lg[8];
#pragma unroll
      for (int u = 0; u < 8; ++u) { const int s = s0 + u, t = dir ? 127 - s : s; const LAS float* lr = lrs + t * 16;
        const f32x4 l0 = *(const LAS f32x4*)lr, l1 = *(const LAS f32x4*)(lr + 4), l2 = *(const LAS f32x4*)(lr + 8), l3 = *(const LAS f32x4*)(lr + 12);
        const float x = bias + l0.x * wv[0] + l0.y * wv[1] + l0.z * wv[2] + l0.w * wv[3] + l1.x * wv[4] + l1.y * wv[5] + l1.z * wv[6] + l1.w * wv[7]
                        + l2.x * wv[8] + l2.y * wv[9] + l2.z * wv[10] + l2.w * wv[11] + l3.x * wv[12] + l3.y * wv[13] + l3.z * wv[14] + l3.w * wv[15];
        lg[u] = logsig_fast(x) * (1.f / 16.f); }
#pragma unroll
      for (int u = 0; u < 8; ++u) { run += lg[u]; tile[u * 64 + lane] = (h16_t)run; }
      LDS_WAIT(); asm volatile("" ::: "memory");
      { const int u = lane >> 3, ch = lane & 7, s = s0 + u, t = dir ? 127 - s : s;
        *(v4u*)(gcs_row_w(GCSL, GCSC, (size_t)gc * 128 + t) + dir * 512 + (k - lane) + ch * 8) = *(const LAS v4u*)(tile + u * 64 + ch * 8); }
      LDS_WAIT(); asm volatile("" ::: "memory");
    }
    GDEC[((gc * 4 + (k >> 7)) * 2 + dir) * 128 + (k & 127)] = fexp(run);
    LDS_WAIT(); asm volatile("" ::: "memory");
  }
}
DEV void gla_u_phase(const bf16_t* K0, const bf16_t* V0, const h16_t* GCSL, const h16_t* GCSC, bf16_t* ST, LAS unsigned char* lds) {
  constexpr int VP = 272, KP = 144;
  LAS bf16_t* Vs = (LAS bf16_t*)lds; LAS bf16_t* Kd = (LAS bf16_t*)(lds + 128 * VP * 2);
  const int tid = threadIdx.x, lane = tid & 63, wid = tid >> 6, r = lane & 15, Qd = lane >> 4;
  for (int task = virt_block(); task < NCH * 4; task += gridDim.x) {
    const int gc = task >> 2, h = task & 3; const size_t r0 = (size_t)gc * 128;
    __syncthreads();
#pragma unroll
    for (int i = 0; i < 8; ++i) { const int cid = tid + 512 * i, row = cid >> 5, ch = cid & 31; *(LAS v4u*)(Vs + row * VP + ch * 8) = *(const v4u*)(V0 + (r0 + row) * 1024 + h * 256 + ch * 8); }
#pragma unroll
    for (int i = 0; i < 4; ++i) { const int cid = tid + 512 * i, t = cid >> 4, ch = cid & 15;
      const v4u kv = *(const v4u*)(K0 + (r0 + t) * 512 + h * 128 + ch * 8);
      const float kf[8] = {__uint_as_float(kv.x << 16), __uint_as_float(kv.x & 0xffff0000u), __uint_as_float(kv.y << 16), __uint_as_float(kv.y & 0xffff0000u), __uint_as_float(kv.z << 16), __uint_as_float(kv.z & 0xffff0000u), __uint_as_float(kv.w << 16), __uint_as_float(kv.w & 0xffff0000u)};
#pragma unroll
      for (int dir = 0; dir < 2; ++dir) {
        const h16x8 ce = *(const h16x8*)(gcs_row(GCSL, GCSC, r0 + (dir ? 0 : 127)) + dir * 512 + h * 128 + ch * 8), ct = *(const h16x8*)(gcs_row(GCSL, GCSC, r0 + t) + dir * 512 + h * 128 + ch * 8);
        v4u o; o.x = pk2(kf[0] * fexp((float)ce[0] - (float)ct[0]), kf[1] * fexp((float)ce[1] - (float)ct[1])); o.y = pk2(kf[2] * fexp((float)ce[2] - (float)ct[2]), kf[3] * fexp((float)ce[3] - (float)ct[3]));
        o.z = pk2(kf[4] * fexp((float)ce[4] - (float)ct[4]), kf[5] * fexp((float)ce[5] - (float)ct[5])); o.w = pk2(kf[6] * fexp((float)ce[6] - (float)ct[6]), kf[7] * fexp((float)ce[7] - (float)ct[7]));
        *(LAS v4u*)(Kd + dir * 128 * KP + t * KP + ch * 8) = o; } }
    __syncthreads();
#pragma unroll 1
    for (int dir = 0; dir < 2; ++dir) {
      const LAS bf16_t* Kb = Kd + dir * 128 * KP;
      f32x4 acc[8][2];
#pragma unroll
      for (int dt = 0; dt < 8; ++dt) { acc[dt][0] = (f32x4){0.f, 0.f, 0.f, 0.f}; acc[dt][1] = (f32x4){0.f, 0.f, 0.f, 0.f}; }
#pragma unroll 1
      for (int k = 0; k < 4; ++k) {
        bf16x8 vf[2];
#pragma unroll
        for (int et = 0; et < 2; ++et) {
          const s16x4 lo = tr_read(Vs + (32 * k + 4 * Qd + (r >> 2)) * VP + 32 * wid + 16 * et + 4 * (r & 3));
          const s16x4 hi = tr_read(Vs + (32 * k + 16 + 4 * Qd + (r >> 2)) * VP + 32 * wid + 16 * et + 4 * (r & 3));
          vf[et] = (bf16x8){lo[0], lo[1], lo[2], lo[3], hi[0], hi[1], hi[2], hi[3]}; }
#pragma unroll
        for (int dt = 0; dt < 8; ++dt) {
          const s16x4 lo = tr_read(Kb + (32 * k + 4 * Qd + (r >> 2)) * KP + 16 * dt + 4 * (r & 3));
          const s16x4 hi = tr_read(Kb + (32 * k + 16 + 4 * Qd + (r >> 2)) * KP + 16 * dt + 4 * (r & 3));
          const bf16x8 kfr = (bf16x8){lo[0], lo[1], lo[2], lo[3], hi[0], hi[1], hi[2], hi[3]};
          acc[dt][0] = __builtin_amdgcn_mfma_f32_16x16x32_bf16(kfr, vf[0], acc[dt][0], 0, 0, 0);
          acc[dt][1] = __builtin_amdgcn_mfma_f32_16x16x32_bf16(kfr, vf[1], acc[dt][1], 0, 0, 0); }
      }
      bf16_t* Sp = ST + (((size_t)gc * 4 + h) * 2 + dir) * 32768;
#pragma unroll
      for (int dt = 0; dt < 8; ++dt)
#pragma unroll
        for (int et = 0; et < 2; ++et) { const f32x4 v = acc[dt][et];
          *(unsigned long long*)(Sp + ((((2 * wid + et) * 4 + (dt >> 1)) * 64 + ((dt & 1) * 2 + (Qd >> 1)) * 16 + r) * 8 + 4 * (Qd & 1))) = (unsigned long long)pk2(v[0], v[1]) | ((unsigned long long)pk2(v[2], v[3]) << 32); }
    }
  }
}
DEV void gla_scan_phase(bf16_t* ST, const float* GDEC, bool wr) {
  for (int item = blockIdx.x * 512 + threadIdx.x; item < 2 * 4 * 2 * 8192; item += gridDim.x * 512) {
    const int e4 = item & 8191, dir = (item >> 13) & 1, h = (item >> 14) & 3, b = item >> 16; const int d0 = 32 * ((e4 >> 7) & 3) + 8 * ((e4 >> 5) & 3) + 4 * (e4 & 1);
    float S0 = 0.f, S1 = 0.f, S2 = 0.f, S3 = 0.f;
#define SCAN_GC(s) (!dir ? ((s) < 2 ? 128 + 2 * b + (s) : b * 64 + ((s) - 2)) : ((s) < 2 ? 128 + 2 * b + (1 - (s)) : b * 64 + (65 - (s))))
    for (int s0 = 0; s0 < 66; s0 += 6) {
      unsigned long long u[6]; f32x4 dec[6];
#pragma unroll
      for (int q = 0; q < 6; ++q) { const int gc = SCAN_GC(s0 + q); u[q] = *(const unsigned long long*)(ST + (((size_t)gc * 4 + h) * 2 + dir) * 32768 + e4 * 4); dec[q] = *(const f32x4*)(GDEC + ((gc * 4 + h) * 2 + dir) * 128 + d0); }
#pragma unroll
      for (int q = 0; q < 6; ++q) { const int gc = SCAN_GC(s0 + q);
        if (wr) *(unsigned long long*)(ST + (((size_t)gc * 4 + h) * 2 + dir) * 32768 + e4 * 4) = (unsigned long long)pk2(S0, S1) | ((unsigned long long)pk2(S2, S3) << 32);
        const unsigned lo = (unsigned)u[q], hi = (unsigned)(u[q] >> 32);
        S0 = dec[q].x * S0 + __uint_as_float(lo << 16); S1 = dec[q].y * S1 + __uint_as_float(lo & 0xffff0000u); S2 = dec[q].z * S2 + __uint_as_float(hi << 16); S3 = dec[q].w * S3 + __uint_as_float(hi & 0xffff0000u); }
    }
#undef SCAN_GC
  }
}
DEV void gla_o_phase(const bf16_t* Q0, const bf16_t* K0, const bf16_t* V0, const h16_t* GCSL, const h16_t* GCSC, const bf16_t* ST, const float* gla_norm, bf16_t* Y0, LAS unsigned char* lds, bool wr) {
  constexpr int VP = 272, KP = 136;
  LAS bf16_t* Vs = (LAS bf16_t*)lds; LAS bf16_t* Kd = (LAS bf16_t*)(lds + 128 * VP * 2);
  const int tid = threadIdx.x, lane = tid & 63, wid = tid >> 6, r = lane & 15, Qd = lane >> 4;
  const float scale = 0.08838834764831845f;
  for (int task = virt_block(); task < NCH * 4; task += gridDim.x) {
    const int gc = task >> 2, h = task & 3; const size_t r0 = (size_t)gc * 128;
    __syncthreads();
#pragma unroll
    for (int i = 0; i < 8; ++i) { const int cid = tid + 512 * i, row = cid >> 5, ch = cid & 31; *(LAS v4u*)(Vs + row * VP + ch * 8) = *(const v4u*)(V0 + (r0 + row) * 1024 + h * 256 + ch * 8); }
#pragma unroll
    for (int i = 0; i < 4; ++i) { const int cid = tid + 512 * i, t = cid >> 4, ch = cid & 15;
      const v4u kv = *(const v4u*)(K0 + (r0 + t) * 512 + h * 128 + ch * 8);
      const float kf[8] = {__uint_as_float(kv.x << 16), __uint_as_float(kv.x & 0xffff0000u), __uint_as_float(kv.y << 16), __uint_as_float(kv.y & 0xffff0000u), __uint_as_float(kv.z << 16), __uint_as_float(kv.z & 0xffff0000u), __uint_as_float(kv.w << 16), __uint_as_float(kv.w & 0xffff0000u)};
#pragma unroll
      for (int dir = 0; dir < 2; ++dir) {
        const h16x8 ct = *(const h16x8*)(gcs_row(GCSL, GCSC, r0 + t) + dir * 512 + h * 128 + ch * 8);
        v4u o; o.x = pk2(kf[0] * fexp(-(float)ct[0]), kf[1] * fexp(-(float)ct[1])); o.y = pk2(kf[2] * fexp(-(float)ct[2]), kf[3] * fexp(-(float)ct[3]));
        o.z = pk2(kf[4] * fexp(-(float)ct[4]), kf[5] * fexp(-(float)ct[5])); o.w = pk2(kf[6] * fexp(-(float)ct[6]), kf[7] * fexp(-(float)ct[7]));
        *(LAS v4u*)(Kd + dir * 128 * KP + t * KP + ch * 8) = o; } }
    __syncthreads();
    const int i = 16 * wid + r;
    f32x4 o[16];
#pragma unroll
    for (int et = 0; et < 16; ++et) o[et] = (f32x4){0.f, 0.f, 0.f, 0.f};
#pragma unroll 1
    for (int dir = 0; dir < 2; ++dir) {
      bf16x8 qd[4];
      { const h16_t* ci = gcs_row(GCSL, GCSC, r0 + i) + dir * 512 + h * 128; const bf16_t* qp = Q0 + (r0 + i) * 512 + h * 128;
#pragma unroll
        for (int ks = 0; ks < 4; ++ks) { const v4u qv = *(const v4u*)(qp + 32 * ks + 8 * Qd); const h16x8 cc = *(const h16x8*)(ci + 32 * ks + 8 * Qd);
          const f32x4 c0 = {(float)cc[0], (float)cc[1], (float)cc[2], (float)cc[3]}, c1 = {(float)cc[4], (float)cc[5], (float)cc[6], (float)cc[7]};
          const unsigned w0 = pk2(__uint_as_float(qv.x << 16) * scale * fexp(c0.x), __uint_as_float(qv.x & 0xffff0000u) * scale * fexp(c0.y));
          const unsigned w1 = pk2(__uint_as_float(qv.y << 16) * scale * fexp(c0.z), __uint_as_float(qv.y & 0xffff0000u) * scale * fexp(c0.w));
          const unsigned w2 = pk2(__uint_as_float(qv.z << 16) * scale * fexp(c1.x), __uint_as_float(qv.z & 0xffff0000u) * scale * fexp(c1.y));
          const unsigned w3 = pk2(__uint_as_float(qv.w << 16) * scale * fexp(c1.z), __uint_as_float(qv.w & 0xffff0000u) * scale * fexp(c1.w));
          qd[ks] = (bf16x8){(short)(w0 & 0xffff), (short)(w0 >> 16), (short)(w1 & 0xffff), (short)(w1 >> 16), (short)(w2 & 0xffff), (short)(w2 >> 16), (short)(w3 & 0xffff), (short)(w3 >> 16)}; } }
      const bf16_t* Sp = ST + (((size_t)gc * 4 + h) * 2 + dir) * 32768 + lane * 8;
      {
        bf16x8 sA[4], sB[4];
#pragma unroll
        for (int q = 0; q < 4; ++q) sA[q] = *(const bf16x8*)(Sp + (q * 4 + 0) * 512);
#pragma unroll
        for (int bi = 0; bi < 16; ++bi) {
          const int ks = bi >> 2, e0 = 4 * (bi & 3);
          if (bi + 1 < 16) { const int ks2 = (bi + 1) >> 2, e2 = 4 * ((bi + 1) & 3);
#pragma unroll
            for (int q = 0; q < 4; ++q) { if (bi & 1) sA[q] = *(const bf16x8*)(Sp + ((e2 + q) * 4 + ks2) * 512); else sB[q] = *(const bf16x8*)(Sp + ((e2 + q) * 4 + ks2) * 512); } }
#pragma unroll
          for (int q = 0; q < 4; ++q) o[e0 + q] = __builtin_amdgcn_mfma_f32_16x16x32_bf16(qd[ks], (bi & 1) ? sB[q] : sA[q], o[e0 + q], 0, 0, 0);
          __builtin_amdgcn_sched_barrier(0);
        }
      }
      const LAS bf16_t* Kb = Kd + dir * 128 * KP;
#pragma unroll 1
      for (int k2 = 0; k2 < 4; ++k2) {
        const bool need = dir ? (2 * k2 + 1 >= wid) : (2 * k2 <= wid);
        if (!need) continue;
        bf16x8 pa;
#pragma unroll
        for (int tt = 0; tt < 2; ++tt) { const int t = 2 * k2 + tt;
          f32x4 c = {0.f, 0.f, 0.f, 0.f};
#pragma unroll
          for (int ks = 0; ks < 4; ++ks) { const bf16x8 kfr = *(const LAS bf16x8*)(Kb + (16 * t + r) * KP + 32 * ks + 8 * Qd); c = __builtin_amdgcn_mfma_f32_16x16x32_bf16(kfr, qd[ks], c, 0, 0, 0); }
          float pv[4];
#pragma unroll
          for (int jj = 0; jj < 4; ++jj) { const int j = 16 * t + 4 * Qd + jj; const bool ok = dir ? (j >= i) : (j <= i); pv[jj] = ok ? c[jj] : 0.f; }
          const unsigned w0 = pk2(pv[0], pv[1]), w1 = pk2(pv[2], pv[3]);
          pa[tt * 4 + 0] = (short)(w0 & 0xffff); pa[tt * 4 + 1] = (short)(w0 >> 16); pa[tt * 4 + 2] = (short)(w1 & 0xffff); pa[tt * 4 + 3] = (short)(w1 >> 16); }
#pragma unroll
        for (int et = 0; et < 16; ++et) {
          const s16x4 lo = tr_read(Vs + (32 * k2 + 4 * Qd + (r >> 2)) * VP + 16 * et + 4 * (r & 3));
          const s16x4 hi = tr_read(Vs + (32 * k2 + 16 + 4 * Qd + (r >> 2)) * VP + 16 * et + 4 * (r & 3));
          const bf16x8 vf = (bf16x8){lo[0], lo[1], lo[2], lo[3], hi[0], hi[1], hi[2], hi[3]};
          o[et] = __builtin_amdgcn_mfma_f32_16x16x32_bf16(pa, vf, o[et], 0, 0, 0); }
      }
    }
    asm volatile("s_nop 15\n\ts_nop 15\n\ts_nop 15\n\ts_nop 15" ::: "memory");
    __syncthreads();
    { constexpr int GP = 264;
      LAS bf16_t* stg = (LAS bf16_t*)lds + wid * (16 * GP);
      float gn_[16];
#pragma unroll
      for (int et = 0; et < 16; ++et) gn_[et] = gla_norm[h * 256 + 16 * et + r];
#pragma unroll
      for (int jj = 0; jj < 4; ++jj) { float ss = 0.f;
#pragma unroll
        for (int et = 0; et < 16; ++et) ss += o[et][jj] * o[et][jj];
        ss += __shfl_xor(ss, 1); ss += __shfl_xor(ss, 2); ss += __shfl_xor(ss, 4); ss += __shfl_xor(ss, 8);
        const float rstd = rsqrtf(ss * (1.f / 256.f) + EPS);
        LAS bf16_t* srow = stg + (4 * Qd + jj) * GP;
#pragma unroll
        for (int e = 0; e < 8; ++e) { const float a0 = o[2 * e][jj] * rstd * gn_[2 * e], a1 = o[2 * e + 1][jj] * rstd * gn_[2 * e + 1];
          const float p0 = __shfl_xor(a0, 1), p1 = __shfl_xor(a1, 1);
          const unsigned w = (r & 1) ? pk2(p1, a1) : pk2(a0, p0); const int col = (r & 1) ? 16 * (2 * e + 1) + r - 1 : 16 * (2 * e) + r;
          *(LAS unsigned*)(srow + col) = w; } }
      LDS_WAIT(); asm volatile("" ::: "memory");
#pragma unroll
      for (int q = 0; q < 8; ++q) { const int c = lane + 64 * q, rowl = c >> 5, ch = c & 31;
        bf16_t* gp = Y0 + (r0 + 16 * wid + rowl) * 2048 + 1024 + h * 256 + ch * 8;
        const v4u ov = *(const LAS v4u*)(stg + rowl * GP + ch * 8), gv = *(const v4u*)gp;
        v4u w; w.x = pk2(__uint_as_float(ov.x << 16) * __uint_as_float(gv.x << 16), __uint_as_float(ov.x & 0xffff0000u) * __uint_as_float(gv.x & 0xffff0000u));
        w.y = pk2(__uint_as_float(ov.y << 16) * __uint_as_float(gv.y << 16), __uint_as_float(ov.y & 0xffff0000u) * __uint_as_float(gv.y & 0xffff0000u));
        w.z = pk2(__uint_as_float(ov.z << 16) * __uint_as_float(gv.z << 16), __uint_as_float(ov.z & 0xffff0000u) * __uint_as_float(gv.z & 0xffff0000u));
        w.w = pk2(__uint_as_float(ov.w << 16) * __uint_as_float(gv.w << 16), __uint_as_float(ov.w & 0xffff0000u) * __uint_as_float(gv.w & 0xffff0000u));
        if (wr) *(v4u*)gp = w; }
      LDS_WAIT(); asm volatile("" ::: "memory"); }
  }
}

typedef __attribute__((address_space(1))) unsigned gu32;
#define RLX_AGENT __ATOMIC_RELAXED, __HIP_MEMORY_SCOPE_AGENT
#define XB_TMO      128
#define XB_XCNT(j)  (256  + 64 * (j))
#define XB_XSUB(j)  (1280 + 64 * (j))
#define XB_XGEN(j)  (2304 + 64 * (j))
#define XB_TOP      3328
#define XB_TOPGEN   3392
#define XCD_BAR_WORDS 3456
#define XB_SPIN_CAP (1u << 18)

__device__ __forceinline__ unsigned xb_ld(unsigned* p)              { return __hip_atomic_load(p, __ATOMIC_RELAXED, __HIP_MEMORY_SCOPE_AGENT); }
__device__ __forceinline__ unsigned xb_add(unsigned* p, unsigned v) { return __hip_atomic_fetch_add(p, v, __ATOMIC_RELAXED, __HIP_MEMORY_SCOPE_AGENT); }
__device__ __forceinline__ unsigned xb_xcc_id() { return (unsigned)__builtin_amdgcn_s_getreg((3 << 11) | 20) & 0xFu; }
#define XB_SPIN(cond, bar) do { unsigned _sp = 0; while (cond) { __builtin_amdgcn_s_sleep(1); \
    if ((++_sp & 255u) == 0u) { if (xb_ld(&(bar)[XB_TMO])) break; if (_sp > XB_SPIN_CAP) { atomicAdd(&(bar)[XB_TMO], 1u); break; } } } } while (0)

struct XcdBarrier {
    unsigned* bar; unsigned x;
    volatile LAS unsigned* st;
};

__device__ __forceinline__ XcdBarrier xcd_barrier_post(unsigned* bar, volatile LAS unsigned* st) {
    XcdBarrier b; b.bar = bar; b.x = xb_xcc_id(); b.st = st;
    if (threadIdx.x == 0) (void)xb_add(&bar[XB_XCNT(b.x)], 1u);
    return b;
}
__device__ __forceinline__ void xcd_barrier_complete(unsigned* bar, unsigned x, unsigned& nloc, unsigned& nx) {
    const unsigned G = gridDim.x * gridDim.y * gridDim.z;
    unsigned sum, cnt, mine, sp = 0u;
    for (;;) {
        sum = 0u; cnt = 0u; mine = 0u;
#pragma unroll
        for (unsigned j = 0; j < 16; ++j) { const unsigned c = xb_ld(&bar[XB_XCNT(j)]); sum += c; cnt += (c > 0u) ? 1u : 0u; mine = (j == x) ? c : mine; }
        if (sum == G) break;
        __builtin_amdgcn_s_sleep(1);
        if ((++sp & 255u) == 0u) { if (xb_ld(&bar[XB_TMO])) break; if (sp > XB_SPIN_CAP) { atomicAdd(&bar[XB_TMO], 1u); break; } }
    }
    nloc = mine > 0u ? mine : 1u; nx = cnt > 0u ? cnt : 1u;
}

__device__ __forceinline__ void xcd_barrier(const XcdBarrier& b) {
    asm volatile("s_waitcnt vmcnt(0)" ::: "memory");
    __syncthreads();
    if (threadIdx.x == 0) {
        unsigned* bar = b.bar;
        __builtin_amdgcn_s_waitcnt(0);
        unsigned nloc = b.st[0], nx = b.st[1];
        if (nloc == 0u) { xcd_barrier_complete(bar, b.x, nloc, nx); b.st[0] = nloc; b.st[1] = nx; }
        const unsigned old = xb_add(&bar[XB_XSUB(b.x)], 1u);
        const unsigned gen = old / nloc;
        if (old + 1u == (gen + 1u) * nloc) {
            __builtin_amdgcn_fence(__ATOMIC_RELEASE, "agent");
            asm volatile("s_waitcnt vmcnt(0)" ::: "memory");
            const unsigned og = xb_add(&bar[XB_TOP], 1u);
            const unsigned tg = og / nx;
            if (og + 1u == (tg + 1u) * nx) xb_add(&bar[XB_TOPGEN], 1u);
            else XB_SPIN(xb_ld(&bar[XB_TOPGEN]) == tg, bar);
            __builtin_amdgcn_fence(__ATOMIC_ACQUIRE, "agent");
            xb_add(&bar[XB_XGEN(b.x)], 1u);
            asm volatile("s_waitcnt vmcnt(0)" ::: "memory");
        } else {
            XB_SPIN(xb_ld(&bar[XB_XGEN(b.x)]) == gen, bar);
            __builtin_amdgcn_fence(__ATOMIC_ACQUIRE, "agent");
            asm volatile("s_waitcnt vmcnt(0)" ::: "memory");
        }
    }
    __syncthreads();
}

__global__ void __launch_bounds__(NWAVES * 64, 2) __attribute__((amdgpu_num_sgpr(92))) mega(Params p) {
  extern __shared__ __attribute__((aligned(16))) unsigned char lds_raw[];
  LAS unsigned char* lds = (LAS unsigned char*)lds_raw;
  volatile LAS unsigned* MISC = (volatile LAS unsigned*)(lds + MISC_OFF);
  if (threadIdx.x < 16) MISC[threadIdx.x] = 0u;
  __syncthreads();
  XcdBarrier bar = xcd_barrier_post((unsigned*)(p.ws + WS_CTL), MISC + 8);
  unsigned char* ws = p.ws;
  float* MOD = (float*)(ws + WS_MOD);
  bf16_t* H0 = (bf16_t*)p.out; float* X1 = p.out;
  const int lo = p.ph_lo, hi = p.ph_hi;
#define IN(k) (lo <= (k) && (k) < hi)
#define SEAM(k) do { if ((k) + 1 < hi) xcd_barrier(bar); } while (0)
#define PH(k, ...) if (IN(k)) { if ((PROBE_MASK >> (k)) & 1u) { const bool wr = (p.rep < 0); (void)wr; __VA_ARGS__; xcd_barrier(bar); } { const bool wr = true; (void)wr; __VA_ARGS__; } SEAM(k); }
  PH(0, prologue_phase(p, lds))
  PH(1, prep_phase(p.in[0], p.in[2], p.in[4], MOD, H0))
  PH(2, {
    pg8::Gemm g{H0, (const bf16_t*)(ws + WS_W1T), MA, E_INP, D}; pg8::StaticOrder S; S.init(MA, E_INP, gridDim.x, (int)blockIdx.x);
    pg8::EpiProj0 E{(bf16_t*)(ws + WS_Y0), (bf16_t*)(ws + WS_XBC), (bf16_t*)(ws + WS_Q0), (bf16_t*)(ws + WS_K0), (bf16_t*)(ws + WS_V0), (float*)(ws + WS_DTLR)};
    pg8::gemm_phase<pg8::EpiProj0, pg8::StaticOrder, true, true>(lds, g, S, E); })
  PH(3, ssd_prep_phase((const bf16_t*)(ws + WS_XBC), p.in[8], p.in[9], (bf16_t*)p.out, (const float*)(ws + WS_DTLR), p.in[10], p.in[11], (float*)((char*)p.out + DO_SDT), (float*)((char*)p.out + DO_SCS), (float*)(ws + WS_SDEC)))
  PH(4, { ssd_u_phase((const bf16_t*)p.out, (const float*)((char*)p.out + DO_SDT), (const float*)((char*)p.out + DO_SCS), (bf16_t*)(ws + WS_STATE), lds);
    { const int nbusy = (NCH * 4) % (int)gridDim.x, nfree = (int)gridDim.x - nbusy;
      const int vb_ = virt_block(); if (vb_ >= nbusy || nfree <= 0) { __syncthreads(); late_weights(p, lds, nfree > 0 ? vb_ - nbusy : vb_, nfree > 0 ? nfree : (int)gridDim.x); } } })
  PH(5, ssd_scan_phase((bf16_t*)(ws + WS_STATE), (const float*)(ws + WS_SDEC), wr))
  PH(6, { ssd_y_phase((const bf16_t*)p.out, (const float*)((char*)p.out + DO_SDT), (const float*)((char*)p.out + DO_SCS), (const bf16_t*)(ws + WS_STATE), p.in[12], (bf16_t*)(ws + WS_Y0), (float*)(ws + WS_SSQ), lds, wr);
    if (wr) gla_cs_phase((const float*)(ws + WS_DTLR), p.in[14], p.in[15], (h16_t*)ws, (h16_t*)p.out, (float*)(ws + WS_GDEC), lds, (unsigned*)(ws + WS_CTL) + CW_CSQ); })
  PH(8, gla_u_phase((const bf16_t*)(ws + WS_K0), (const bf16_t*)(ws + WS_V0), (const h16_t*)ws, (const h16_t*)p.out, (bf16_t*)(ws + WS_STATE), lds))
  PH(9, gla_scan_phase((bf16_t*)(ws + WS_STATE), (const float*)(ws + WS_GDEC), wr))
  PH(10, gla_o_phase((const bf16_t*)(ws + WS_Q0), (const bf16_t*)(ws + WS_K0), (const bf16_t*)(ws + WS_V0), (const h16_t*)ws, (const h16_t*)p.out, (const bf16_t*)(ws + WS_STATE), p.in[16], (bf16_t*)(ws + WS_Y0), lds, wr))
  PH(11, {
    pg8::Gemm g{(const bf16_t*)(ws + WS_Y0), (const bf16_t*)(ws + WS_W2T), ML, D, 2048}; pg8::StaticOrder S; S.init(ML, D, gridDim.x, (int)blockIdx.x);
    const float* SSQ = (const float*)(ws + WS_SSQ);
    LAS float* rs = (LAS float*)(lds + 131072);
    { pg8::Unit u0; if (S.next(0, u0) && threadIdx.x < 256) { const size_t row = (size_t)u0.pm * 256 + threadIdx.x;
        const float r0 = rsqrtf((SSQ[(row * 2 + 0) * 2] + SSQ[(row * 2 + 0) * 2 + 1]) * (1.f / 512.f) + EPS), r1 = rsqrtf((SSQ[(row * 2 + 1) * 2] + SSQ[(row * 2 + 1) * 2 + 1]) * (1.f / 512.f) + EPS);
        rs[threadIdx.x * 2] = r0 / r1; rs[threadIdx.x * 2 + 1] = r1; } }
    __syncthreads();
    float* SSQ1 = (float*)(ws + WS_SSQ1); bf16_t* H1 = (bf16_t*)(ws + WS_H1); const float* g1 = p.in[18]; const float* MOD1 = MOD + 3 * 3072;
    pg8::EpiResidH E{p.in[0], X1, MOD, g1, MOD1, H1, SSQ1};
    pg8::gemm_phase<pg8::EpiResidH, pg8::StaticOrder, true, true, true>(lds, g, S, E, rs);
    const float* ctx = p.in[2]; const float* gate = MOD + 2 * 3072 + 2048; const float* sc1c = MOD1 + 2 * 3072 + 1024;
    small_gemm_splitk((const bf16_t*)(ws + WS_Y0) + (size_t)ML * 2048, 2048, (const bf16_t*)(ws + WS_W2T), 2048, 2048, MC, D, lds, SSQ1 + ML, SSQ + (size_t)ML * 4,
               [=](int m, int n, float v, float vn) { const float x1 = ctx[(size_t)m * D + n] + gate[n] * v, x1n = ctx[(size_t)m * D + (n ^ 1)] + gate[n ^ 1] * vn;
                 if (!(n & 1)) *(unsigned*)(H1 + (size_t)(ML + m) * D + n) = pk2(x1 * g1[n] * (1.f + sc1c[n]), x1n * g1[n + 1] * (1.f + sc1c[n + 1])); return x1 * x1; }); })
  PH(13, {
    pg8::Gemm g{(const bf16_t*)(ws + WS_H1), (const bf16_t*)(ws + WS_W3T), ML, O_IN, D}; pg8::StaticOrder S; S.init(ML, O_IN, gridDim.x, (int)blockIdx.x);
    pg8::EpiProj1 E{(bf16_t*)(ws + WS_K1), (bf16_t*)(ws + WS_V1), (bf16_t*)(ws + WS_Q1), (bf16_t*)(ws + WS_G1), p.in[22], p.in[23], (const float*)(ws + WS_ROPE), (LAS float*)(lds + 131072), (const float*)(ws + WS_SSQ1), (const float*)(ws + WS_CB)};
    pg8::gemm_phase<pg8::EpiProj1, pg8::StaticOrder, true, true>(lds, g, S, E);
    bf16_t* K1 = (bf16_t*)(ws + WS_K1); bf16_t* V1 = (bf16_t*)(ws + WS_V1);
    small_gemm_splitk((const bf16_t*)(ws + WS_H1) + (size_t)ML * D, D, (const bf16_t*)(ws + WS_W3T), D, D, MC, 1024, lds, nullptr, nullptr,
               [=](int m, int n, float v, float vn) { if (n & 1) return 0.f; const float* CB = (const float*)(ws + WS_CB) + 2 * O_IN; const float rs1 = rsqrtf(((const float*)(ws + WS_SSQ1))[ML + m] * (1.f / 1024.f) + EPS);
                 const unsigned w = pk2(v * rs1 + CB[n], vn * rs1 + CB[n + 1]);
                 if (n < 512) *(unsigned*)(K1 + (size_t)(ML + m) * 512 + n) = w; else *(unsigned*)(V1 + (size_t)(ML + m) * 512 + (n - 512)) = w; return 0.f; }); })
  PH(15, attn_phase((bf16_t*)(ws + WS_Q1), (const bf16_t*)(ws + WS_K1), (const bf16_t*)(ws + WS_V1), (const bf16_t*)(ws + WS_G1), p.in[24], p.in[22], p.in[23], lds, wr))
  PH(16, {
    pg8::Gemm g{(const bf16_t*)(ws + WS_Q1), (const bf16_t*)(ws + WS_W4T), ML, D, 2048}; pg8::StaticOrder S; S.init(ML, D, gridDim.x, (int)blockIdx.x);
    pg8::EpiResid E{X1, p.out, MOD + 3 * 3072, wr};
    pg8::gemm_phase<pg8::EpiResid, pg8::StaticOrder, true, true>(lds, g, S, E); })
#undef PH
#undef IN
#undef SEAM
}
extern "C" void kernel_launch(void* const* d_in, const int* in_sizes, int n_in, void* d_out, int out_size, void* d_ws, size_t ws_size, hipStream_t stream) {
  static int grid_blocks = 0;
  if (!grid_blocks) {
    int dev = 0, cus = 0, per_cu = 0;
    hipGetDevice(&dev);
    hipDeviceGetAttribute(&cus, hipDeviceAttributeMultiprocessorCount, dev);
    hipFuncSetAttribute((const void*)mega, hipFuncAttributeMaxDynamicSharedMemorySize, LDS_BYTES);
    hipOccupancyMaxActiveBlocksPerMultiprocessor(&per_cu, (const void*)mega, NWAVES * 64, LDS_BYTES);
    if (per_cu < 1) { fprintf(stderr, "kernel_launch: occupancy query says %d blocks per CU\n", per_cu); per_cu = 1; }
    if (per_cu > 1) per_cu = 1;
    grid_blocks = cus * per_cu;
  }
  hipMemsetAsync((char*)d_ws + WS_CTL, 0, 256 * 1024, stream);
  Params base{};
  for (int i = 0; i < 26; ++i) base.in[i] = (const float*)d_in[i];
  base.out = (float*)d_out; base.ws = (unsigned char*)d_ws;
  auto launch = [&](int lo, int hi) {
    Params p = base; p.ph_lo = lo; p.ph_hi = hi; p.rep = (int)PROBE_MASK; void* args[] = {&p};
    hipError_t e = hipLaunchCooperativeKernel((const void*)mega, dim3(grid_blocks), dim3(NWAVES * 64), args, LDS_BYTES, stream);
    if (e != hipSuccess) fprintf(stderr, "cooperative launch failed: %s (grid %d)\n", hipGetErrorString(e), grid_blocks);
  };
  launch(0, 17);
}
```

Baseline: 1.130 ms.

## Software-pipeline LDS loads with MFMA and prefetch next attention task

Restructures several phases at once. The attention QK and PV loops and the GLA state MFMA loop now double or triple buffer their LDS fragment loads, with sched_barriers so that reads overlap MFMAs. The attention task loop prefetches the next task's Q and first K/V tile before the epilogue. Weight-transpose loads are batched into registers, the modulation GEMV loop is fully unrolled, the depthwise conv loads a 20-row register window, and W1 transpose work is reassigned toward spare waves. The goal is to hide LDS and global latency, at the cost of higher register pressure and a tangled task-iteration expression.

Result: faster. 1.096 ms (-3.0%).

```diff
diff --git a/kernel.hip b/kernel.hip
--- a/kernel.hip
+++ b/kernel.hip
@@ -401,8 +401,11 @@
 }
 DEV int qk_pos(int d) { const int a = d >> 6, s = (d >> 5) & 1, f = d & 31; return 32 * (2 * a + (f >> 4)) + 8 * ((f >> 2) & 3) + 4 * s + (f & 3); }
 DEV void transpose_item(const float* W, int K, int N, int k0, int n0, bf16_t* WT, int drow0, LAS float* scr, int lane, int headbase = -1, const float* kscale = nullptr, const float* shv = nullptr, float* cb = nullptr) {
-#pragma unroll 8
-  for (int i = 0; i < 32; ++i) { const int kk = 2 * i + (lane >> 5); scr[kk * 33 + (lane & 31)] = W[(size_t)(k0 + kk) * N + n0 + (lane & 31)]; }
+  { float wv_[32];
+#pragma unroll
+    for (int i = 0; i < 32; ++i) { const int kk = 2 * i + (lane >> 5); wv_[i] = W[(size_t)(k0 + kk) * N + n0 + (lane & 31)]; }
+#pragma unroll
+    for (int i = 0; i < 32; ++i) { const int kk = 2 * i + (lane >> 5); scr[kk * 33 + (lane & 31)] = wv_[i]; } }
   LDS_WAIT(); asm volatile("" ::: "memory");
   if (cb) {
     const int nn = lane & 31, hf = lane >> 5; float s0 = 0.f, s1 = 0.f, s2 = 0.f;
@@ -432,7 +435,7 @@
       const int l = task / 96, n0 = (task % 96) * 32; const float* w = l ? p.in[19] : p.in[5]; const float* bb = l ? p.in[20] : p.in[6];
       const int col = tid & 31, ks = tid >> 5;
       float a0 = 0.f, a1 = 0.f, a2 = 0.f;
-#pragma unroll 16
+#pragma unroll 64
       for (int k = ks * 64; k < ks * 64 + 64; ++k) { const float wv = w[(size_t)k * 3072 + n0 + col]; a0 += sc[k] * wv; a1 += sc[1024 + k] * wv; a2 += sc[2048 + k] * wv; }
       part[(ks * 3 + 0) * 32 + col] = a0; part[(ks * 3 + 1) * 32 + col] = a1; part[(ks * 3 + 2) * 32 + col] = a2;
       __syncthreads();
@@ -452,7 +455,9 @@
     LAS float* scr = (LAS float*)(lds + wave * 16384);
     const int gw = blockIdx.x * NWAVES + wave, NGW = gridDim.x * NWAVES;
     constexpr int I1 = 16 * 178;
-    for (int it = gw; it < I1; it += NGW) { const int kb = it / 178, nb = it % 178; transpose_item(p.in[7], 1024, E_IN, 64 * kb, 32 * nb, (bf16_t*)(ws + WS_W1T), w1_dest_row(32 * nb), scr, lane); }
+    const int nfree = (NGW > 192 * NWAVES) ? NGW - 192 * NWAVES : 0;
+    for (int it = gw; it < I1; it = (it < NGW && nfree > 0 && gw >= 192 * NWAVES) ? NGW + (gw - 192 * NWAVES) : ((nfree > 0 && gw >= 192 * NWAVES) ? it + nfree : (nfree > 0 ? I1 : it + NGW))) {
+      const int kb = it / 178, nb = it % 178; transpose_item(p.in[7], 1024, E_IN, 64 * kb, 32 * nb, (bf16_t*)(ws + WS_W1T), w1_dest_row(32 * nb), scr, lane); }
   }
 }
 DEV void late_weights(const Params& p, LAS unsigned char* lds, int vblock, int nvblocks) {
@@ -605,21 +610,16 @@
 #pragma unroll
     for (int o = 1; o < 64; o <<= 1) { a = fmaxf(a, __shfl_xor(a, o)); b = fmaxf(b, __shfl_xor(b, o)); }
     mb = a * b * 11.313708498984761f * 1.4426950408889634f; }
-  for (int task = virt_block(); task < 1024; task += gridDim.x) {
-    const int b = task >> 9, kvh = (task >> 7) & 3, qt = task & 127;
-    const int hq = kvh * 4 + (wid >> 1), qoff = (wid & 1) * 32;
-    const size_t qrow0 = (size_t)b * SEQ + qt * 64 + qoff;
-    bf16x8 qf[2][4];
-#pragma unroll
-    for (int m = 0; m < 2; ++m)
-#pragma unroll
-      for (int ks = 0; ks < 4; ++ks) qf[m][ks] = *(const bf16x8*)(Q1 + (qrow0 + 16 * m + r) * 2048 + hq * 128 + ks * 32 + 8 * Qd);
-    const int tlo = (2 - qt) > 0 ? (2 - qt) : 0, thi = (129 - qt) < 4 ? (129 - qt) : 4, nband = thi - tlo + 1, ntile = nband + 4;
-    const int skey = tid >> 4, sch = tid & 15;
-    float gk[8];
-    { const int dA = ((sch >> 2) >> 1) * 64 + 16 * ((sch >> 2) & 1) + 4 * (sch & 3); const f32x4 ga = *(const f32x4*)(kn + dA), gb_ = *(const f32x4*)(kn + dA + 32);
-      gk[0] = ga.x; gk[1] = ga.y; gk[2] = ga.z; gk[3] = ga.w; gk[4] = gb_.x; gk[5] = gb_.y; gk[6] = gb_.z; gk[7] = gb_.w; }
-    v4u kreg[2], vreg[2];
+  const int skey = tid >> 4, sch = tid & 15;
+  float gk[8];
+  { const int dA = ((sch >> 2) >> 1) * 64 + 16 * ((sch >> 2) & 1) + 4 * (sch & 3); const f32x4 ga = *(const f32x4*)(kn + dA), gb_ = *(const f32x4*)(kn + dA + 32);
+    gk[0] = ga.x; gk[1] = ga.y; gk[2] = ga.z; gk[3] = ga.w; gk[4] = gb_.x; gk[5] = gb_.y; gk[6] = gb_.z; gk[7] = gb_.w; }
+  int task = virt_block(); if (task >= 1024) return;
+  int b, kvh, qt, hq, qoff, tlo, nband, ntile; size_t qrow0;
+  bf16x8 qf[2][4]; v4u kreg[2], vreg[2];
+#define SET_TASK(tk) do { b = (tk) >> 9; kvh = ((tk) >> 7) & 3; qt = (tk) & 127; hq = kvh * 4 + (wid >> 1); qoff = (wid & 1) * 32; qrow0 = (size_t)b * SEQ + qt * 64 + qoff; \
+    tlo = (2 - qt) > 0 ? (2 - qt) : 0; { const int thi_ = (129 - qt) < 4 ? (129 - qt) : 4; nband = thi_ - tlo + 1; } ntile = nband + 4; } while (0)
+#define LOAD_Q() do { _Pragma("unroll") for (int m_ = 0; m_ < 2; ++m_) _Pragma("unroll") for (int ks_ = 0; ks_ < 4; ++ks_) qf[m_][ks_] = *(const bf16x8*)(Q1 + (qrow0 + 16 * m_ + r) * 2048 + hq * 128 + ks_ * 32 + 8 * Qd); } while (0)
 #define TILE_ROW0(i) ((i) < nband ? (size_t)b * SEQ + (size_t)(qt - 2 + tlo + (i)) * 64 : (size_t)ML + b * CTXL + ((i) - nband) * 64)
 #define LOAD_TILE(i) do { const size_t r0_ = TILE_ROW0(i); _Pragma("unroll") for (int h_ = 0; h_ < 2; ++h_) { const size_t go_ = (r0_ + skey + 32 * h_) * 512 + kvh * 128 + sch * 8; kreg[h_] = *(const v4u*)(K1 + go_); vreg[h_] = *(const v4u*)(V1 + go_); } } while (0)
 #define STORE_TILE(buf, ti) do { const bool ctx_ = (ti) >= nband; _Pragma("unroll") for (int h_ = 0; h_ < 2; ++h_) { v4u kw_ = kreg[h_]; \
@@ -629,7 +629,8 @@
         const float rs_ = rsqrtf(ss_ * (1.f / 128.f) + EPS); _Pragma("unroll") for (int e_ = 0; e_ < 8; ++e_) v_[e_] *= rs_ * gk[e_]; \
         kw_.x = pk2(v_[0], v_[1]); kw_.y = pk2(v_[2], v_[3]); kw_.z = pk2(v_[4], v_[5]); kw_.w = pk2(v_[6], v_[7]); } \
       *(LAS v4u*)(Ks + (buf) * 64 * KP + (skey + 32 * h_) * KP + sch * 8) = kw_; *(LAS v4u*)(Vs + (buf) * 64 * VP + (skey + 32 * h_) * VP + sch * 8) = vreg[h_]; } } while (0)
-    LOAD_TILE(0);
+  SET_TASK(task); LOAD_Q(); LOAD_TILE(0);
+  for (;;) {
     __syncthreads();
     STORE_TILE(0, 0);
     __syncthreads();
@@ -647,41 +648,55 @@
       f32x4 s[4][2];
 #pragma unroll
       for (int t = 0; t < 4; ++t) { s[t][0] = (f32x4){-mb, -mb, -mb, -mb}; s[t][1] = (f32x4){-mb, -mb, -mb, -mb}; }
-#pragma unroll
-      for (int ks = 0; ks < 4; ++ks)
-#pragma unroll
-        for (int t = 0; t < 4; ++t) { const bf16x8 kf = *(const LAS bf16x8*)(Kb + (16 * t + r) * KP + ks * 32 + 8 * Qd);
-          s[t][0] = __builtin_amdgcn_mfma_f32_16x16x32_bf16(kf, qf[0][ks], s[t][0], 0, 0, 0);
-          s[t][1] = __builtin_amdgcn_mfma_f32_16x16x32_bf16(kf, qf[1][ks], s[t][1], 0, 0, 0); }
+      {
+        bf16x8 kA[2], kB[2];
+#define LDK(dst, g_) do { _Pragma("unroll") for (int q_ = 0; q_ < 2; ++q_) dst[q_] = *(const LAS bf16x8*)(Kb + (16 * (((g_) & 1) * 2 + q_) + r) * KP + ((g_) >> 1) * 32 + 8 * Qd); } while (0)
+#define MMK(src_, g_) do { _Pragma("unroll") for (int q_ = 0; q_ < 2; ++q_) { const int t_ = ((g_) & 1) * 2 + q_, ks_ = (g_) >> 1; s[t_][0] = __builtin_amdgcn_mfma_f32_16x16x32_bf16(src_[q_], qf[0][ks_], s[t_][0], 0, 0, 0); s[t_][1] = __builtin_amdgcn_mfma_f32_16x16x32_bf16(src_[q_], qf[1][ks_], s[t_][1], 0, 0, 0); } } while (0)
+        LDK(kA, 0); LDK(kB, 1); __builtin_amdgcn_sched_barrier(0);
+        MMK(kA, 0); __builtin_amdgcn_sched_barrier(0); LDK(kA, 2); __builtin_amdgcn_sched_barrier(0);
+        MMK(kB, 1); __builtin_amdgcn_sched_barrier(0); LDK(kB, 3); __builtin_amdgcn_sched_barrier(0);
+        MMK(kA, 2); __builtin_amdgcn_sched_barrier(0); LDK(kA, 4); __builtin_amdgcn_sched_barrier(0);
+        MMK(kB, 3); __builtin_amdgcn_sched_barrier(0); LDK(kB, 5); __builtin_amdgcn_sched_barrier(0);
+        MMK(kA, 4); __builtin_amdgcn_sched_barrier(0); LDK(kA, 6); __builtin_amdgcn_sched_barrier(0);
+        MMK(kB, 5); __builtin_amdgcn_sched_barrier(0); LDK(kB, 7); __builtin_amdgcn_sched_barrier(0);
+        MMK(kA, 6); __builtin_amdgcn_sched_barrier(0);
+        MMK(kB, 7); __builtin_amdgcn_sched_barrier(0);
+#undef LDK
+#undef MMK
+      }
       bf16x8 pa[2][2];
-#pragma unroll
-      for (int m = 0; m < 2; ++m) { const int qi = qoff + 16 * m + r;
-#pragma unroll
-        for (int t = 0; t < 4; ++t) {
-          float pv[4];
-#pragma unroll
-          for (int j = 0; j < 4; ++j) { const int kj = 16 * t + 4 * Qd + j; float pj = __builtin_amdgcn_exp2f(s[t][m][j]);
-            if (mtype != 0) { if (mtype == 1) pj = (kj >= qi) ? pj : 0.f; else pj = (kj <= qi) ? pj : 0.f; }
-            pv[j] = pj; lsum[m] += pj; }
-          const unsigned w0 = pk2(pv[0], pv[1]), w1 = pk2(pv[2], pv[3]);
-          pa[m][t >> 1][(t & 1) * 4 + 0] = (short)(w0 & 0xffff); pa[m][t >> 1][(t & 1) * 4 + 1] = (short)(w0 >> 16);
-          pa[m][t >> 1][(t & 1) * 4 + 2] = (short)(w1 & 0xffff); pa[m][t >> 1][(t & 1) * 4 + 3] = (short)(w1 >> 16); } }
-#pragma unroll
-      for (int k2 = 0; k2 < 2; ++k2)
-#pragma unroll
-        for (int n = 0; n < 8; ++n) {
-          const s16x4 lo = tr_read(Vb + (32 * k2 + 4 * Qd + (r >> 2)) * VP + 16 * n + 4 * (r & 3));
-          const s16x4 hi = tr_read(Vb + (32 * k2 + 16 + 4 * Qd + (r >> 2)) * VP + 16 * n + 4 * (r & 3));
-          const bf16x8 vf = (bf16x8){lo[0], lo[1], lo[2], lo[3], hi[0], hi[1], hi[2], hi[3]};
-          o[0][n] = __builtin_amdgcn_mfma_f32_16x16x32_bf16(pa[0][k2], vf, o[0][n], 0, 0, 0);
-          o[1][n] = __builtin_amdgcn_mfma_f32_16x16x32_bf16(pa[1][k2], vf, o[1][n], 0, 0, 0); }
+#define EXP_BLOCK(MT) do { _Pragma("unroll") for (int m = 0; m < 2; ++m) { const int qi = qoff + 16 * m + r; \
+        _Pragma("unroll") for (int t = 0; t < 4; ++t) { float pv[4]; \
+          _Pragma("unroll") for (int j = 0; j < 4; ++j) { const int kj = 16 * t + 4 * Qd + j; float pj = __builtin_amdgcn_exp2f(s[t][m][j]); \
+            if (MT == 1) pj = (kj >= qi) ? pj : 0.f; else if (MT == 2) pj = (kj <= qi) ? pj : 0.f; \
+            pv[j] = pj; lsum[m] += pj; } \
+          const unsigned w0 = pk2(pv[0], pv[1]), w1 = pk2(pv[2], pv[3]); \
+          pa[m][t >> 1][(t & 1) * 4 + 0] = (short)(w0 & 0xffff); pa[m][t >> 1][(t & 1) * 4 + 1] = (short)(w0 >> 16); \
+          pa[m][t >> 1][(t & 1) * 4 + 2] = (short)(w1 & 0xffff); pa[m][t >> 1][(t & 1) * 4 + 3] = (short)(w1 >> 16); } } } while (0)
+      if (mtype == 0) EXP_BLOCK(0); else if (mtype == 1) EXP_BLOCK(1); else EXP_BLOCK(2);
+#undef EXP_BLOCK
+      {
+        bf16x8 vA[4], vB[4];
+#define LDV(dst, g_) do { _Pragma("unroll") for (int q_ = 0; q_ < 4; ++q_) { const int k2_ = (g_) >> 1, n_ = ((g_) & 1) * 4 + q_; \
+          const s16x4 lo = tr_read(Vb + (32 * k2_ + 4 * Qd + (r >> 2)) * VP + 16 * n_ + 4 * (r & 3)); const s16x4 hi = tr_read(Vb + (32 * k2_ + 16 + 4 * Qd + (r >> 2)) * VP + 16 * n_ + 4 * (r & 3)); \
+          dst[q_] = (bf16x8){lo[0], lo[1], lo[2], lo[3], hi[0], hi[1], hi[2], hi[3]}; } } while (0)
+#define MMV(src_, g_) do { _Pragma("unroll") for (int q_ = 0; q_ < 4; ++q_) { const int k2_ = (g_) >> 1, n_ = ((g_) & 1) * 4 + q_; \
+          o[0][n_] = __builtin_amdgcn_mfma_f32_16x16x32_bf16(pa[0][k2_], src_[q_], o[0][n_], 0, 0, 0); o[1][n_] = __builtin_amdgcn_mfma_f32_16x16x32_bf16(pa[1][k2_], src_[q_], o[1][n_], 0, 0, 0); } } while (0)
+        LDV(vA, 0); LDV(vB, 1); __builtin_amdgcn_sched_barrier(0);
+        MMV(vA, 0); __builtin_amdgcn_sched_barrier(0); LDV(vA, 2); __builtin_amdgcn_sched_barrier(0);
+        MMV(vB, 1); __builtin_amdgcn_sched_barrier(0); LDV(vB, 3); __builtin_amdgcn_sched_barrier(0);
+        MMV(vA, 2); __builtin_amdgcn_sched_barrier(0);
+        MMV(vB, 3); __builtin_amdgcn_sched_barrier(0);
+#undef LDV
+#undef MMV
+      }
       if (i + 1 < ntile) STORE_TILE(buf ^ 1, i + 1);
       __syncthreads();
     }
-#undef TILE_ROW0
-#undef LOAD_TILE
-#undef STORE_TILE
-    const float sk = __builtin_amdgcn_exp2f(sink[hq] * 1.4426950408889634f - mb);
+    const int hq_c = hq; const size_t qrow0_c = qrow0;
+    const int ntask = task + (int)gridDim.x; const bool more = ntask < 1024;
+    if (more) { SET_TASK(ntask); LOAD_Q(); LOAD_TILE(0); }
+    const float sk = __builtin_amdgcn_exp2f(sink[hq_c] * 1.4426950408889634f - mb);
 #pragma unroll
     for (int m = 0; m < 2; ++m) { float l = lsum[m]; l += __shfl_xor(l, 16); l += __shfl_xor(l, 32); if (Qd == 0) dsc[wid * 32 + 16 * m + r] = 1.f / (l + sk); }
     LDS_WAIT(); asm volatile("" ::: "memory");
@@ -694,7 +709,7 @@
           for (int n = 0; n < 8; ++n) stg[(16 * m + 4 * Qd + j) * 136 + 16 * n + r] = f2bf(o[m][n][j] * inv); }
       LDS_WAIT(); asm volatile("" ::: "memory");
 #pragma unroll
-      for (int q = 0; q < 8; ++q) { const int c = lane + 64 * q, rowl = c >> 4, ch = c & 15; const size_t go = (qrow0 + rowl) * 2048 + hq * 128 + ch * 8;
+      for (int q = 0; q < 8; ++q) { const int c = lane + 64 * q, rowl = c >> 4, ch = c & 15; const size_t go = (qrow0_c + rowl) * 2048 + hq_c * 128 + ch * 8;
         const v4u ov = *(const LAS v4u*)(stg + rowl * 136 + ch * 8), gv = *(const v4u*)(G1 + go);
         v4u w; w.x = pk2(__uint_as_float(ov.x << 16) * __uint_as_float(gv.x << 16), __uint_as_float(ov.x & 0xffff0000u) * __uint_as_float(gv.x & 0xffff0000u));
         w.y = pk2(__uint_as_float(ov.y << 16) * __uint_as_float(gv.y << 16), __uint_as_float(ov.y & 0xffff0000u) * __uint_as_float(gv.y & 0xffff0000u));
@@ -702,7 +717,14 @@
         w.w = pk2(__uint_as_float(ov.w << 16) * __uint_as_float(gv.w << 16), __uint_as_float(ov.w & 0xffff0000u) * __uint_as_float(gv.w & 0xffff0000u));
         if (wr) *(v4u*)(Q1 + go) = w; }
       LDS_WAIT(); asm volatile("" ::: "memory"); }
-  }
+    if (!more) break;
+    task = ntask;
+  }
+#undef TILE_ROW0
+#undef LOAD_TILE
+#undef STORE_TILE
+#undef SET_TASK
+#undef LOAD_Q
 }
 
 constexpr size_t DO_SDT = 50 * MiB, DO_SCS = 53 * MiB;
@@ -720,12 +742,15 @@
       w[k][0] = w0.x; w[k][1] = w0.y; w[k][2] = w0.z; w[k][3] = w0.w; w[k][4] = w1.x; w[k][5] = w1.y; w[k][6] = w1.z; w[k][7] = w1.w; }
     { const f32x4 b0 = *(const f32x4*)(cb + c8), b1 = *(const f32x4*)(cb + c8 + 4); bias[0] = b0.x; bias[1] = b0.y; bias[2] = b0.z; bias[3] = b0.w; bias[4] = b1.x; bias[5] = b1.y; bias[6] = b1.z; bias[7] = b1.w; }
     const v4u zero4 = {0u, 0u, 0u, 0u};
-    v4u win[4];
-#pragma unroll
-    for (int q = 0; q < 4; ++q) { const int tt = t0 - 2 + q; win[q] = (tt >= 0 && tt < len) ? *(const v4u*)(XBC + (size_t)(row0 - 2 + q) * 1536 + c8) : zero4; }
-#pragma unroll 4
-    for (int i = 0; i < 32; ++i) {
-      const int tt = t0 + i + 2; const v4u nx = (tt < len) ? *(const v4u*)(XBC + (size_t)(row0 + i + 2) * 1536 + c8) : zero4;
+#pragma unroll 1
+    for (int hf = 0; hf < 2; ++hf) {
+    v4u xr[20];
+#pragma unroll
+    for (int q = 0; q < 20; ++q) { const int tt = t0 + 16 * hf - 2 + q; xr[q] = (tt >= 0 && tt < len) ? *(const v4u*)(XBC + (size_t)(row0 + 16 * hf - 2 + q) * 1536 + c8) : zero4; }
+    v4u win[4] = {xr[0], xr[1], xr[2], xr[3]};
+#pragma unroll
+    for (int i0 = 0; i0 < 16; ++i0) { const int i = 16 * hf + i0;
+      const v4u nx = xr[i0 + 4];
       float acc[8];
 #pragma unroll
       for (int e = 0; e < 8; ++e) acc[e] = bias[e];
@@ -736,7 +761,7 @@
       v4u o; o.x = pk2(silu_fast(acc[0]), silu_fast(acc[1])); o.y = pk2(silu_fast(acc[2]), silu_fast(acc[3])); o.z = pk2(silu_fast(acc[4]), silu_fast(acc[5])); o.w = pk2(silu_fast(acc[6]), silu_fast(acc[7]));
       *(v4u*)(XC + (size_t)(row0 + i) * 1536 + c8) = o;
       win[0] = win[1]; win[1] = win[2]; win[2] = win[3]; win[3] = nx;
-    }
+    } }
   }
   {
     const int lane = threadIdx.x & 63, wave = threadIdx.x >> 6, cl = lane & 7, seg = lane >> 3;
@@ -779,7 +804,7 @@
       f32x4 acc[8][2];
 #pragma unroll
       for (int nt = 0; nt < 8; ++nt) { acc[nt][0] = (f32x4){0.f, 0.f, 0.f, 0.f}; acc[nt][1] = (f32x4){0.f, 0.f, 0.f, 0.f}; }
-#pragma unroll 1
+#pragma unroll
       for (int k = 0; k < 4; ++k) {
         const f32x4 wlo = *(const LAS f32x4*)(wt + 32 * k + 4 * Qd), whi = *(const LAS f32x4*)(wt + 32 * k + 16 + 4 * Qd);
         bf16x8 xf[2];
@@ -1032,21 +1057,52 @@
       f32x4 acc[8][2];
 #pragma unroll
       for (int dt = 0; dt < 8; ++dt) { acc[dt][0] = (f32x4){0.f, 0.f, 0.f, 0.f}; acc[dt][1] = (f32x4){0.f, 0.f, 0.f, 0.f}; }
-#pragma unroll 1
-      for (int k = 0; k < 4; ++k) {
-        bf16x8 vf[2];
-#pragma unroll
-        for (int et = 0; et < 2; ++et) {
-          const s16x4 lo = tr_read(Vs + (32 * k + 4 * Qd + (r >> 2)) * VP + 32 * wid + 16 * et + 4 * (r & 3));
-          const s16x4 hi = tr_read(Vs + (32 * k + 16 + 4 * Qd + (r >> 2)) * VP + 32 * wid + 16 * et + 4 * (r & 3));
-          vf[et] = (bf16x8){lo[0], lo[1], lo[2], lo[3], hi[0], hi[1], hi[2], hi[3]}; }
-#pragma unroll
-        for (int dt = 0; dt < 8; ++dt) {
-          const s16x4 lo = tr_read(Kb + (32 * k + 4 * Qd + (r >> 2)) * KP + 16 * dt + 4 * (r & 3));
-          const s16x4 hi = tr_read(Kb + (32 * k + 16 + 4 * Qd + (r >> 2)) * KP + 16 * dt + 4 * (r & 3));
-          const bf16x8 kfr = (bf16x8){lo[0], lo[1], lo[2], lo[3], hi[0], hi[1], hi[2], hi[3]};
-          acc[dt][0] = __builtin_amdgcn_mfma_f32_16x16x32_bf16(kfr, vf[0], acc[dt][0], 0, 0, 0);
-          acc[dt][1] = __builtin_amdgcn_mfma_f32_16x16x32_bf16(kfr, vf[1], acc[dt][1], 0, 0, 0); }
+      {
+        bf16x8 vfA[2], vfB[2], kA[2], kB[2], kC[2];
+#define LDVF(dst, k_) do { _Pragma("unroll") for (int et = 0; et < 2; ++et) { const s16x4 lo = tr_read(Vs + (32 * (k_) + 4 * Qd + (r >> 2)) * VP + 32 * wid + 16 * et + 4 * (r & 3)); const s16x4 hi = tr_read(Vs + (32 * (k_) + 16 + 4 * Qd + (r >> 2)) * VP + 32 * wid + 16 * et + 4 * (r & 3)); \
+          dst[et] = (bf16x8){lo[0], lo[1], lo[2], lo[3], hi[0], hi[1], hi[2], hi[3]}; } } while (0)
+#define LDKF(dst, g_) do { _Pragma("unroll") for (int q_ = 0; q_ < 2; ++q_) { const int k_ = (g_) >> 2, dt_ = ((g_) & 3) * 2 + q_; const s16x4 lo = tr_read(Kb + (32 * k_ + 4 * Qd + (r >> 2)) * KP + 16 * dt_ + 4 * (r & 3)); const s16x4 hi = tr_read(Kb + (32 * k_ + 16 + 4 * Qd + (r >> 2)) * KP + 16 * dt_ + 4 * (r & 3)); \
+          dst[q_] = (bf16x8){lo[0], lo[1], lo[2], lo[3], hi[0], hi[1], hi[2], hi[3]}; } } while (0)
+#define MMKF(src_, g_) do { _Pragma("unroll") for (int q_ = 0; q_ < 2; ++q_) { const int dt_ = ((g_) & 3) * 2 + q_; \
+          if ((((g_) >> 2) & 1) == 0) { acc[dt_][0] = __builtin_amdgcn_mfma_f32_16x16x32_bf16(src_[q_], vfA[0], acc[dt_][0], 0, 0, 0); acc[dt_][1] = __builtin_amdgcn_mfma_f32_16x16x32_bf16(src_[q_], vfA[1], acc[dt_][1], 0, 0, 0); } \
+          else { acc[dt_][0] = __builtin_amdgcn_mfma_f32_16x16x32_bf16(src_[q_], vfB[0], acc[dt_][0], 0, 0, 0); acc[dt_][1] = __builtin_amdgcn_mfma_f32_16x16x32_bf16(src_[q_], vfB[1], acc[dt_][1], 0, 0, 0); } } } while (0)
+        LDVF(vfA, 0); LDVF(vfB, 1);
+        LDKF(kA, 0);
+        LDKF(kB, 1);
+        LDKF(kC, 2);
+        __builtin_amdgcn_sched_barrier(0);
+        MMKF(kA, 0); __builtin_amdgcn_sched_barrier(0);
+        LDKF(kA, 3); __builtin_amdgcn_sched_barrier(0);
+        MMKF(kB, 1); __builtin_amdgcn_sched_barrier(0);
+        LDKF(kB, 4); __builtin_amdgcn_sched_barrier(0);
+        MMKF(kC, 2); __builtin_amdgcn_sched_barrier(0);
+        LDKF(kC, 5); __builtin_amdgcn_sched_barrier(0);
+        MMKF(kA, 3); __builtin_amdgcn_sched_barrier(0); LDVF(vfA, 2); __builtin_amdgcn_sched_barrier(0);
+        LDKF(kA, 6); __builtin_amdgcn_sched_barrier(0);
+        MMKF(kB, 4); __builtin_amdgcn_sched_barrier(0);
+        LDKF(kB, 7); __builtin_amdgcn_sched_barrier(0);
+        MMKF(kC, 5); __builtin_amdgcn_sched_barrier(0);
+        LDKF(kC, 8); __builtin_amdgcn_sched_barrier(0);
+        MMKF(kA, 6); __builtin_amdgcn_sched_barrier(0);
+        LDKF(kA, 9); __builtin_amdgcn_sched_barrier(0);
+        MMKF(kB, 7); __builtin_amdgcn_sched_barrier(0); LDVF(vfB, 3); __builtin_amdgcn_sched_barrier(0);
+        LDKF(kB, 10); __builtin_amdgcn_sched_barrier(0);
+        MMKF(kC, 8); __builtin_amdgcn_sched_barrier(0);
+        LDKF(kC, 11); __builtin_amdgcn_sched_barrier(0);
+        MMKF(kA, 9); __builtin_amdgcn_sched_barrier(0);
+        LDKF(kA, 12); __builtin_amdgcn_sched_barrier(0);
+        MMKF(kB, 10); __builtin_amdgcn_sched_barrier(0);
+        LDKF(kB, 13); __builtin_amdgcn_sched_barrier(0);
+        MMKF(kC, 11); __builtin_amdgcn_sched_barrier(0);
+        LDKF(kC, 14); __builtin_amdgcn_sched_barrier(0);
+        MMKF(kA, 12); __builtin_amdgcn_sched_barrier(0);
+        LDKF(kA, 15); __builtin_amdgcn_sched_barrier(0);
+        MMKF(kB, 13); __builtin_amdgcn_sched_barrier(0);
+        MMKF(kC, 14); __builtin_amdgcn_sched_barrier(0);
+        MMKF(kA, 15); __builtin_amdgcn_sched_barrier(0);
+#undef LDVF
+#undef LDKF
+#undef MMKF
       }
       bf16_t* Sp = ST + (((size_t)gc * 4 + h) * 2 + dir) * 32768;
 #pragma unroll
```
